# Performance work log

Hardware: AMD Instinct MI355X
Metric: run time of the kernel (lower is better)

The kernel has to match this reference:

```python
"""One inference step of a YOCO-style hybrid decoder trunk (DEPTH layers: DEPTH//2 RWKV-7 layers, then
DEPTH - DEPTH//2 sliding-window sink-attention layers that share ONE K/V), with 4-head memory
cross-attention inside every layer, run for a prompt group and a sample group with the same weights.

Inputs (float32 unless stated):
  x_prompt          (BATCH, SEQ, D_MODEL)         new prompts, positions 0..SEQ-1
  x_sample          (DEC_BATCH, DEC_SEQ, D_MODEL) new tokens at positions PAST_LEN..PAST_LEN+DEC_SEQ-1
  state_rwkv_shift  (N_A, DEC_BATCH, RWKV_COLS)   combined-projection row of position PAST_LEN-1 (token shift)
  state_rwkv_wkv    (N_A, DEC_BATCH, RWKV_HEADS, HEAD_DIM, HEAD_DIM)  RWKV-7 matrix state (value x key)
  cache_swa_k/v     (DEC_BATCH, min(WINDOW, PAST_LEN), SWA_KV_HEADS, HEAD_DIM)  last window rows of the shared K/V
  cache_mem_k/v     (DEPTH, DEC_BATCH, N_MEM, MEM_HEADS, HEAD_DIM)   per-layer memory keys / values
  mem_prompt        (BATCH, N_MEM, D_MODEL)       memory tokens of the prompt group
  followed by the weights.
Output tuple:
  (y_prompt (BATCH, SEQ, D_MODEL), y_sample (DEC_BATCH, DEC_SEQ, D_MODEL),
   p_rwkv_shift (N_A, BATCH, RWKV_COLS), p_rwkv_wkv (N_A, BATCH, RWKV_HEADS, HEAD_DIM, HEAD_DIM),
   p_swa_k, p_swa_v (BATCH, min(WINDOW, SEQ), SWA_KV_HEADS, HEAD_DIM),
   p_mem_k, p_mem_v (DEPTH, BATCH, N_MEM, MEM_HEADS, HEAD_DIM),
   s_rwkv_shift (N_A, DEC_BATCH, RWKV_COLS), s_rwkv_wkv (N_A, DEC_BATCH, RWKV_HEADS, HEAD_DIM, HEAD_DIM),
   s_swa_k, s_swa_v (DEC_BATCH, min(WINDOW, PAST_LEN), SWA_KV_HEADS, HEAD_DIM))
"""
import functools
import jax, jax.numpy as jnp
from jax import lax

D_MODEL = 1024
BATCH = 2
SEQ = 8192
DEPTH = 2
DEC_BATCH = 128
DEC_SEQ = 4
PAST_LEN = 16384

HEAD_DIM = 64
MIX_WIDTH = D_MODEL
MEM_HEADS = 4
MEM_WIDTH = MEM_HEADS * HEAD_DIM
MAIN_WIDTH = MIX_WIDTH - MEM_WIDTH
RWKV_HEADS = MAIN_WIDTH // HEAD_DIM
DECAY_LORA = 64
AAA_LORA = 64
GATE_LORA = 128
RWKV_COLS = 3 * MAIN_WIDTH + DECAY_LORA + AAA_LORA + GATE_LORA
A_IN_COLS = RWKV_COLS + MEM_WIDTH
SWA_Q_HEADS = MAIN_WIDTH // HEAD_DIM
SWA_KV_HEADS = 4
SWA_GROUP = SWA_Q_HEADS // SWA_KV_HEADS
KV_WIDTH = SWA_KV_HEADS * HEAD_DIM
WINDOW = 128
BLOCK = 128
N_MEM = 256
D_FF = 4 * D_MODEL
N_A = DEPTH // 2
N_B = DEPTH - N_A
ROPE_THETA = 10000.0
NORM_EPS = 1e-6
LNX_EPS = 6.4e-4
L2_EPS = 1e-12
ATTN_SCALE = HEAD_DIM ** -0.5


def rms_norm(x, g):
    xf = x.astype(jnp.float32)
    y = xf * lax.rsqrt(jnp.mean(xf * xf, axis=-1, keepdims=True) + NORM_EPS)
    return (y * g.astype(jnp.float32)).astype(x.dtype)


def rope(x, pos):
    half = HEAD_DIM // 2
    freqs = jnp.power(ROPE_THETA, -jnp.arange(half, dtype=jnp.float32) / half)
    ang = pos.astype(jnp.float32)[:, None] * freqs[None, :]
    cos, sin = jnp.cos(ang)[:, None, :], jnp.sin(ang)[:, None, :]
    xf = x.astype(jnp.float32)
    x1, x2 = xf[..., :half], xf[..., half:]
    return jnp.concatenate([x1 * cos - x2 * sin, x2 * cos + x1 * sin], axis=-1).astype(x.dtype)


def wkv_scan(r, w, k, v, a, b, S0):
    def step(S, inp):
        r_t, w_t, k_t, v_t, a_t, b_t = inp
        sa = jnp.einsum('bhij,bhj->bhi', S, a_t)
        S = S * w_t[:, :, None, :] + sa[..., None] * b_t[:, :, None, :] + v_t[..., None] * k_t[:, :, None, :]
        return S, jnp.einsum('bhij,bhj->bhi', S, r_t)
    xs = tuple(jnp.moveaxis(t, 1, 0) for t in (r, w, k, v, a, b))
    S, ys = lax.scan(step, S0, xs)
    return jnp.moveaxis(ys, 0, 1), S


def rwkv_time_mix(p, shift_prev, wkv_prev, mu, w_w2, w0, w_a2, a0, w_g2, k_k, k_a, r_k, lnx_w, lnx_b):
    B, T, _ = p.shape
    f32 = jnp.float32
    pf = p.astype(f32)
    prev = jnp.concatenate([shift_prev.astype(f32)[:, None], pf[:, :-1]], axis=1)
    ps = pf + (prev - pf) * mu.astype(f32)
    i1, i2, i3 = MAIN_WIDTH, 2 * MAIN_WIDTH, 3 * MAIN_WIDTH
    i4, i5 = i3 + DECAY_LORA, i3 + DECAY_LORA + AAA_LORA
    r, k, v, wd, ad, gd = jnp.split(ps, [i1, i2, i3, i4, i5], axis=-1)
    w_log = -jax.nn.softplus(-(w0.astype(f32) + jnp.tanh(wd) @ w_w2.astype(f32))) - 0.5
    decay = jnp.exp(-jnp.exp(w_log))
    a = jax.nn.sigmoid(a0.astype(f32) + ad @ w_a2.astype(f32))
    g = jax.nn.sigmoid(gd) @ w_g2.astype(f32)
    hs = lambda t: t.reshape(B, T, RWKV_HEADS, HEAD_DIM)
    kk = hs(k * k_k.astype(f32))
    kk = kk / jnp.maximum(jnp.linalg.norm(kk, axis=-1, keepdims=True), L2_EPS)
    k = k * (1.0 + (a - 1.0) * k_a.astype(f32))
    r_h, k_h, v_h, a_h = hs(r), hs(k), hs(v), hs(a)
    y, wkv = wkv_scan(r_h, hs(decay), k_h, v_h, -kk, kk * a_h, wkv_prev.astype(f32))
    mean = jnp.mean(y, axis=-1, keepdims=True)
    var = jnp.mean(jnp.square(y - mean), axis=-1, keepdims=True)
    y = ((y - mean) * lax.rsqrt(var + LNX_EPS)).reshape(B, T, MAIN_WIDTH) * lnx_w.astype(f32) + lnx_b.astype(f32)
    bonus = jnp.sum(r_h * k_h * r_k.astype(f32), axis=-1, keepdims=True) * v_h
    out = (y + bonus.reshape(B, T, MAIN_WIDTH)) * g
    return out.astype(p.dtype), p[:, -1], wkv.astype(wkv_prev.dtype)


def memory_kv(mem, g_norm, w_kv, g_knorm):
    B, M, _ = mem.shape
    kv = rms_norm(mem, g_norm) @ w_kv
    k = rms_norm(kv[..., :MEM_WIDTH].reshape(B, M, MEM_HEADS, HEAD_DIM), g_knorm)
    v = kv[..., MEM_WIDTH:].reshape(B, M, MEM_HEADS, HEAD_DIM)
    return k, v


def memory_attention(q, g_qnorm, mem_k, mem_v):
    B, T, _ = q.shape
    qh = rms_norm(q.reshape(B, T, MEM_HEADS, HEAD_DIM), g_qnorm)
    s = jnp.einsum('bthd,bmhd->bhtm', qh, mem_k, preferred_element_type=jnp.float32) * ATTN_SCALE
    p = jax.nn.softmax(s, axis=-1).astype(mem_v.dtype)
    return jnp.einsum('bhtm,bmhd->bthd', p, mem_v).reshape(B, T, MEM_WIDTH)


def sink_attention(q, k, v, mask, sinks):
    s = jnp.einsum('...qhgd,...khd->...hgqk', q, k, preferred_element_type=jnp.float32) * ATTN_SCALE
    s = jnp.where(mask[..., None, None, :, :], s, -jnp.inf)
    sink = sinks.astype(jnp.float32).reshape(SWA_KV_HEADS, SWA_GROUP, 1, 1)
    m = jnp.maximum(jnp.max(s, axis=-1, keepdims=True), sink)
    p = jnp.exp(s - m)
    p = p / (jnp.sum(p, axis=-1, keepdims=True) + jnp.exp(sink - m))
    return jnp.einsum('...hgqk,...khd->...qhgd', p.astype(v.dtype), v)


def swa_prompt_context(k, v):
    B, T = k.shape[:2]
    nb = T // BLOCK
    def band(t):
        tr = jnp.concatenate([jnp.zeros_like(t[:, :BLOCK]), t], axis=1)
        tr = tr.reshape(B, nb + 1, BLOCK, SWA_KV_HEADS, HEAD_DIM)
        return jnp.concatenate([tr[:, :-1], tr[:, 1:]], axis=2)
    kb, vb = band(k), band(v)
    blk = jnp.arange(nb)[:, None] * BLOCK
    qpos = blk + jnp.arange(BLOCK)[None, :]
    kpos = blk - BLOCK + jnp.arange(2 * BLOCK)[None, :]
    rel = qpos[:, :, None] - kpos[:, None, :]
    mask = (rel >= 0) & (rel < WINDOW) & (kpos[:, None, :] >= 0)
    def attend(q, sinks):
        qb = q.reshape(B, nb, BLOCK, SWA_KV_HEADS, SWA_GROUP, HEAD_DIM)
        return sink_attention(qb, kb, vb, mask, sinks).reshape(B, T, MAIN_WIDTH)
    win = min(WINDOW, T)
    return attend, k[:, T - win:], v[:, T - win:]


def swa_sample_context(k, v, k_buf, v_buf):
    B, T = k.shape[:2]
    W = k_buf.shape[1]
    kc = jnp.concatenate([k_buf.astype(k.dtype), k], axis=1)
    vc = jnp.concatenate([v_buf.astype(v.dtype), v], axis=1)
    qpos = PAST_LEN + jnp.arange(T)
    kpos = PAST_LEN - W + jnp.arange(W + T)
    rel = qpos[:, None] - kpos[None, :]
    mask = (rel >= 0) & (rel < WINDOW)
    def attend(q, sinks):
        qh = q.reshape(B, T, SWA_KV_HEADS, SWA_GROUP, HEAD_DIM)
        return sink_attention(qh, kc, vc, mask, sinks).reshape(B, T, MAIN_WIDTH)
    return attend, kc[:, T:], vc[:, T:]


def trunk(x, pos, mem_k, mem_v, shift0, wkv0, make_swa, *, norm_mix, norm_mlp, w_out, w_up, w_down,
          mem_qnorm, w_in_a, shift_mu, w_w2, w0, w_a2, a0, w_g2, k_k, k_a, r_k, lnx_w, lnx_b,
          w_in_b, swa_qnorm, sinks, kv_norm, w_kv, swa_knorm):
    B, T, _ = x.shape
    h = x
    new_shift, new_wkv = [], []
    attend = k_state = v_state = None
    for l in range(DEPTH):
        hn = rms_norm(h, norm_mix[l])
        if l < N_A:
            proj = hn @ w_in_a[l]
            main, sh, st = rwkv_time_mix(proj[..., :RWKV_COLS], shift0[l], wkv0[l], shift_mu[l], w_w2[l],
                                         w0[l], w_a2[l], a0[l], w_g2[l], k_k[l], k_a[l], r_k[l],
                                         lnx_w[l], lnx_b[l])
            new_shift.append(sh)
            new_wkv.append(st)
            q_mem = proj[..., RWKV_COLS:]
        else:
            j = l - N_A
            proj = hn @ w_in_b[j]
            q = rms_norm(proj[..., :MAIN_WIDTH].reshape(B, T, SWA_Q_HEADS, HEAD_DIM), swa_qnorm[j])
            main = attend(rope(q, pos), sinks[j])
            q_mem = proj[..., MAIN_WIDTH:]
        mem_o = memory_attention(q_mem, mem_qnorm[l], mem_k[l], mem_v[l])
        h = h + jnp.concatenate([main, mem_o], axis=-1) @ w_out[l]
        hn = rms_norm(h, norm_mlp[l])
        h = h + jnp.square(jax.nn.relu(hn @ w_up[l])) @ w_down[l]
        if l == N_A - 1:
            kv = rms_norm(h, kv_norm) @ w_kv
            k_sh = rope(rms_norm(kv[..., :KV_WIDTH].reshape(B, T, SWA_KV_HEADS, HEAD_DIM), swa_knorm), pos)
            v_sh = kv[..., KV_WIDTH:].reshape(B, T, SWA_KV_HEADS, HEAD_DIM)
            attend, k_state, v_state = make_swa(k_sh, v_sh)
    return h, jnp.stack(new_shift), jnp.stack(new_wkv), k_state, v_state


def setup_inputs(seed: int = 0) -> dict:
    key = jax.random.key(seed)
    ks = iter(jax.random.split(key, 48))
    def nrm(shape, scale=1.0):
        return jax.random.normal(next(ks), shape, jnp.float32) * scale
    def gain(shape):
        return 1.0 + nrm(shape, 0.05)
    def unif(shape, lo, hi):
        return jax.random.uniform(next(ks), shape, jnp.float32, lo, hi)
    win = min(WINDOW, PAST_LEN)
    return {
        "x_prompt": nrm((BATCH, SEQ, D_MODEL)),
        "x_sample": nrm((DEC_BATCH, DEC_SEQ, D_MODEL)),
        "state_rwkv_shift": nrm((N_A, DEC_BATCH, RWKV_COLS)),
        "state_rwkv_wkv": nrm((N_A, DEC_BATCH, RWKV_HEADS, HEAD_DIM, HEAD_DIM), 0.5),
        "cache_swa_k": nrm((DEC_BATCH, win, SWA_KV_HEADS, HEAD_DIM)),
        "cache_swa_v": nrm((DEC_BATCH, win, SWA_KV_HEADS, HEAD_DIM)),
        "cache_mem_k": nrm((DEPTH, DEC_BATCH, N_MEM, MEM_HEADS, HEAD_DIM)),
        "cache_mem_v": nrm((DEPTH, DEC_BATCH, N_MEM, MEM_HEADS, HEAD_DIM)),
        "mem_prompt": nrm((BATCH, N_MEM, D_MODEL)),
        "norm_mix": gain((DEPTH, D_MODEL)),
        "norm_mlp": gain((DEPTH, D_MODEL)),
        "w_out": nrm((DEPTH, MIX_WIDTH, D_MODEL), MIX_WIDTH ** -0.5),
        "w_up": nrm((DEPTH, D_MODEL, D_FF), D_MODEL ** -0.5),
        "w_down": nrm((DEPTH, D_FF, D_MODEL), D_FF ** -0.5),
        "mem_norm": gain((DEPTH, D_MODEL)),
        "w_mem_kv": nrm((DEPTH, D_MODEL, 2 * MEM_WIDTH), D_MODEL ** -0.5),
        "mem_qnorm": gain((DEPTH, HEAD_DIM)),
        "mem_knorm": gain((DEPTH, HEAD_DIM)),
        "w_in_a": nrm((N_A, D_MODEL, A_IN_COLS), D_MODEL ** -0.5),
        "shift_mu": unif((N_A, RWKV_COLS), 0.0, 1.0),
        "w_w2": nrm((N_A, DECAY_LORA, MAIN_WIDTH), 0.1),
        "w0": unif((N_A, MAIN_WIDTH), -6.5, -1.5),
        "w_a2": nrm((N_A, AAA_LORA, MAIN_WIDTH), AAA_LORA ** -0.5),
        "a0": nrm((N_A, MAIN_WIDTH), 0.1),
        "w_g2": nrm((N_A, GATE_LORA, MAIN_WIDTH), GATE_LORA ** -0.5),
        "k_k": 0.85 + nrm((N_A, MAIN_WIDTH), 0.05),
        "k_a": gain((N_A, MAIN_WIDTH)),
        "r_k": nrm((N_A, RWKV_HEADS, HEAD_DIM), 0.1),
        "lnx_w": gain((N_A, MAIN_WIDTH)),
        "lnx_b": nrm((N_A, MAIN_WIDTH), 0.02),
        "w_in_b": nrm((N_B, D_MODEL, MIX_WIDTH), D_MODEL ** -0.5),
        "swa_qnorm": gain((N_B, HEAD_DIM)),
        "sinks": nrm((N_B, SWA_Q_HEADS)),
        "kv_norm": gain((D_MODEL,)),
        "w_kv": nrm((D_MODEL, 2 * KV_WIDTH), D_MODEL ** -0.5),
        "swa_knorm": gain((HEAD_DIM,)),
    }


def reference(x_prompt, x_sample, state_rwkv_shift, state_rwkv_wkv, cache_swa_k, cache_swa_v,
              cache_mem_k, cache_mem_v, mem_prompt,
              norm_mix, norm_mlp, w_out, w_up, w_down, mem_norm, w_mem_kv, mem_qnorm, mem_knorm,
              w_in_a, shift_mu, w_w2, w0, w_a2, a0, w_g2, k_k, k_a, r_k, lnx_w, lnx_b,
              w_in_b, swa_qnorm, sinks, kv_norm, w_kv, swa_knorm):
    run = functools.partial(
        trunk, norm_mix=norm_mix, norm_mlp=norm_mlp, w_out=w_out, w_up=w_up, w_down=w_down,
        mem_qnorm=mem_qnorm, w_in_a=w_in_a, shift_mu=shift_mu, w_w2=w_w2, w0=w0, w_a2=w_a2, a0=a0,
        w_g2=w_g2, k_k=k_k, k_a=k_a, r_k=r_k, lnx_w=lnx_w, lnx_b=lnx_b, w_in_b=w_in_b,
        swa_qnorm=swa_qnorm, sinks=sinks, kv_norm=kv_norm, w_kv=w_kv, swa_knorm=swa_knorm)

    B, T, _ = x_prompt.shape
    mem_kv_p = [memory_kv(mem_prompt, mem_norm[l], w_mem_kv[l], mem_knorm[l]) for l in range(DEPTH)]
    p_mem_k = jnp.stack([kv[0] for kv in mem_kv_p])
    p_mem_v = jnp.stack([kv[1] for kv in mem_kv_p])
    shift0 = jnp.zeros((N_A, B, RWKV_COLS), x_prompt.dtype)
    wkv0 = jnp.zeros((N_A, B, RWKV_HEADS, HEAD_DIM, HEAD_DIM), x_prompt.dtype)
    y_prompt, p_shift, p_wkv, p_swa_k, p_swa_v = run(
        x_prompt, jnp.arange(T), p_mem_k, p_mem_v, shift0, wkv0, swa_prompt_context)

    Ts = x_sample.shape[1]
    sample_ctx = functools.partial(swa_sample_context, k_buf=cache_swa_k, v_buf=cache_swa_v)
    y_sample, s_shift, s_wkv, s_swa_k, s_swa_v = run(
        x_sample, PAST_LEN + jnp.arange(Ts), cache_mem_k, cache_mem_v, state_rwkv_shift, state_rwkv_wkv,
        sample_ctx)

    return (y_prompt, y_sample, p_shift, p_wkv, p_swa_k, p_swa_v, p_mem_k, p_mem_v,
            s_shift, s_wkv, s_swa_k, s_swa_v)
```

## Files before the change

kernel.hip:

```cpp
#include <hip/hip_runtime.h>
#include <cstdio>
#include <cstdint>
namespace pg8 {
#define PG8_LAS __attribute__((address_space(3)))
typedef unsigned short bf16_t;
typedef short bf16x8 __attribute__((ext_vector_type(8)));
typedef float f32x4 __attribute__((ext_vector_type(4)));
typedef unsigned u32x4 __attribute__((ext_vector_type(4)));
constexpr int BM = 256, BK = 64, HALF = 128, HTB = HALF * BK * 2  , STAGE_BYTES = 8 * HTB, NXCD = 8, WGM = 8;

__host__ __device__ __forceinline__ int lds_byte(int r, int c) { const int st = (r >> 4) * 2 + (c >> 5), rr = r & 15, cc = c & 31, ob = rr * 64 + cc * 2; return st * 1024 + (ob ^ (((ob >> 9) & 1) << 5)); }
__host__ __device__ __forceinline__ void stage_rc(int b, int& R, int& C) { const int st = b / 1024, sb = b % 1024, swz = sb ^ (((sb >> 9) & 1) << 5); R = (st >> 1) * 16 + swz / 64; C = (st & 1) * 32 + (swz % 64) / 2; }
__host__ __device__ __forceinline__ int perm32(int rho) { const int n = rho >> 4, i = rho & 15; return 8 * (i >> 2) + 4 * n + (i & 3); }

struct Unit { int pm, pn, kt0, nt; };
struct Gemm { const bf16_t* A; const bf16_t* Bt; int M, N, K; };

struct StaticOrder {
    int nM, nN, nwg, G, c, ntf;
    __host__ __device__ void init(int M, int N, int G_, int c_, int K_) { nM = M / BM; nN = N / BM; nwg = nM * nN; G = G_; c = c_; ntf = K_ / BK; }
    __host__ __device__ bool next(int i, Unit& u) const {
        const long L = (long)i * G + c; if (L >= nwg) return false;
        int wgid = (int)L; { const int q = nwg / NXCD, r = nwg % NXCD, xcd = wgid % NXCD, off = wgid / NXCD; wgid = (xcd < r ? xcd * (q + 1) : r * (q + 1) + (xcd - r) * q) + off; }
        const int nig = WGM * nN, gid = wgid / nig, fm = gid * WGM, gsz = (nM - fm) < WGM ? (nM - fm) : WGM;
        u.pm = fm + ((wgid % nig) % gsz); u.pn = (wgid % nig) / gsz; u.kt0 = 0; u.nt = ntf; return true;
    }
    __device__ __forceinline__ void a_ready(const Unit&) const {}
    __device__ __forceinline__ void done(const Unit&) const {}
};
struct TailOrder {
    StaticOrder P; int S, ntf;
    __host__ __device__ void init(int G_, int c_, int K_, int S_) { P.init(64 * BM, 4 * BM, G_, c_, K_); S = S_; ntf = K_ / BK; }
    __host__ __device__ bool next(int i, Unit& u) const {
        const long L = (long)i * P.G + P.c; if (L >= 256 + 8 * S) return false;
        const int Li = (int)L; const bool prm = Li < 256;
        const int w0 = prm ? Li : 0, wg = (w0 % NXCD) * (256 / NXCD) + w0 / NXCD, nig = WGM * 4, gid = wg / nig, fm = gid * WGM;
        const int pmP = fm + ((wg % nig) % WGM), pnP = (wg % nig) / WGM;
        const int Ls = prm ? 0 : Li - 256, tile = Ls / S, sl = Ls % S, nts = ntf / S;
        u.pm = prm ? pmP : 64 + (tile >> 2); u.pn = prm ? pnP : (tile & 3); u.nt = prm ? ntf : nts; u.kt0 = prm ? 0 : sl * nts; return true;
    }
    __device__ __forceinline__ void a_ready(const Unit&) const {}
    __device__ __forceinline__ void done(const Unit&) const {}
};


typedef float f32x2_t __attribute__((ext_vector_type(2))); typedef __bf16 bf16x2_t __attribute__((ext_vector_type(2)));
__device__ __forceinline__ unsigned cvt_pk_bf16(float lo, float hi) { f32x2_t v = {lo, hi}; bf16x2_t b = __builtin_convertvector(v, bf16x2_t); return __builtin_bit_cast(unsigned, b); }
__device__ __forceinline__ u32x4 pack8(f32x4 v0, f32x4 v1) { u32x4 w; w.x = cvt_pk_bf16(v0[0], v0[1]); w.y = cvt_pk_bf16(v0[2], v0[3]); w.z = cvt_pk_bf16(v1[0], v1[1]); w.w = cvt_pk_bf16(v1[2], v1[3]); return w; }

template <int M> __device__ __forceinline__ float swz_xor(float v) { return __int_as_float(__builtin_amdgcn_ds_swizzle(__float_as_int(v), (M << 10) | 0x1f)); }
__device__ __forceinline__ float add_x32(float v) { auto r = __builtin_amdgcn_permlane32_swap(__float_as_uint(v), __float_as_uint(v), false, false); return __uint_as_float(r[0]) + __uint_as_float(r[1]); }
__device__ __forceinline__ float max_x32(float v) { auto r = __builtin_amdgcn_permlane32_swap(__float_as_uint(v), __float_as_uint(v), false, false); return fmaxf(__uint_as_float(r[0]), __uint_as_float(r[1])); }
__device__ __forceinline__ float add_x16(float v) { return v + swz_xor<16>(v); }
__device__ __forceinline__ float hsum4(f32x4 a) { return (a[0] + a[1]) + (a[2] + a[3]); }
__device__ __forceinline__ float row_rstd(const float* ssq, int row) {
    const f32x4* p = (const f32x4*)(ssq + (size_t)row * 16);
    const f32x4 a = p[0], b = p[1], c = p[2], d = p[3];
    const float s = (hsum4(a) + hsum4(b)) + (hsum4(c) + hsum4(d));
    return rsqrtf(s * (1.0f / 1024.0f) + 1e-6f);
}
template <int ACT> struct EpiScaleBf16 {
    static constexpr bool PERM = true, AFTER_DRAIN = false;
    bf16_t* O; int ldc; const float* ssq;
    __device__ __forceinline__ void operator()(const f32x4 (&acc)[2][2][4][2], const Unit& u, int wr, int wc, int fr_, int fq_) const {
        int fr = fr_, fq = fq_; asm volatile("" : "+v"(fr), "+v"(fq));
        const int row0 = u.pm * BM + wr * 64 + fr, col0 = u.pn * BM + wc * 32 + 8 * fq;
#pragma unroll
        for (int ai = 0; ai < 2; ++ai)
#pragma unroll
            for (int m = 0; m < 4; ++m) { const int row = row0 + ai * HALF + m * 16; const float rs = row_rstd(ssq, row); bf16_t* rowp = O + (size_t)row * ldc + col0;
#pragma unroll
                for (int bj = 0; bj < 2; ++bj) { f32x4 v0 = acc[ai][bj][m][0] * rs, v1 = acc[ai][bj][m][1] * rs;
                    if (ACT == 1) {
#pragma unroll
                        for (int e = 0; e < 4; ++e) { const float a = fmaxf(v0[e], 0.f), b = fmaxf(v1[e], 0.f); v0[e] = a * a; v1[e] = b * b; } }
                    *(u32x4*)(rowp + bj * HALF) = pack8(v0, v1); } }
    }
};
struct EpiResid {
    static constexpr bool PERM = true, AFTER_DRAIN = false;
    const float* base; const float* base2; int split; float* out; bf16_t* hb; float* ssq_out; float* slab; int S;
    __device__ __forceinline__ void operator()(const f32x4 (&acc)[2][2][4][2], const Unit& u, int wr, int wc, int fr_, int fq_) const {
        int fr = fr_, fq = fq_; asm volatile("" : "+v"(fr), "+v"(fq));
        if (slab && u.pm >= 64) {
            float* sp = slab + ((size_t)((((u.pm - 64) << 2) + u.pn) * S + u.kt0 / u.nt) << 16) + (size_t)(wr * 64 + fr) * 256 + wc * 32 + 8 * fq;
#pragma unroll
            for (int ai = 0; ai < 2; ++ai)
#pragma unroll
                for (int m = 0; m < 4; ++m)
#pragma unroll
                    for (int bj = 0; bj < 2; ++bj) { float* p = sp + (size_t)(ai * HALF + m * 16) * 256 + bj * HALF; *(f32x4*)p = acc[ai][bj][m][0]; *(f32x4*)(p + 4) = acc[ai][bj][m][1]; }
            return;
        }
        const int row0 = u.pm * BM + wr * 64 + fr, col0 = u.pn * BM + wc * 32 + 8 * fq;
#pragma unroll
        for (int ai = 0; ai < 2; ++ai)
#pragma unroll
            for (int m = 0; m < 4; ++m) { const int row = row0 + ai * HALF + m * 16;
                const float* bp = (row < split ? base + (size_t)row * 1024 : base2 + (size_t)(row - split) * 1024) + col0;
                float* op = out + (size_t)row * 1024 + col0; float ss = 0.f;
#pragma unroll
                for (int bj = 0; bj < 2; ++bj) { const f32x4 b0 = *(const f32x4*)(bp + bj * HALF), b1 = *(const f32x4*)(bp + bj * HALF + 4);
                    const f32x4 h0 = b0 + acc[ai][bj][m][0], h1 = b1 + acc[ai][bj][m][1];
                    *(f32x4*)(op + bj * HALF) = h0; *(f32x4*)(op + bj * HALF + 4) = h1;
                    if (hb) *(u32x4*)(hb + (size_t)row * 1024 + col0 + bj * HALF) = pack8(h0, h1);
                    ss += hsum4(h0 * h0) + hsum4(h1 * h1); }
                if (ssq_out) { ss = add_x16(ss); ss = add_x32(ss); if (fq == 0) ssq_out[(size_t)row * 16 + u.pn * 4 + wc] = ss; }
                if (m & 1) asm volatile("" ::: "memory"); }
    }
};
template <class Epi, class Sched, bool ALIGN_EPI = false, bool SP2 = false>
__device__ __forceinline__ void gemm_phase(PG8_LAS unsigned char* lds, const Gemm g, const Sched& S, const Epi& E, int wid_in, int lane_in) {
    const int wid = wid_in, lane = lane_in, tid = wid * 64 + lane, wr = wid >> 2, wc = wid & 3, fr = lane & 15, fq = lane >> 4;
    const int K = g.K;
    unsigned voffA[2], voffB[2];
#pragma unroll
    for (int i = 0; i < 2; ++i) { int R, C; stage_rc(tid * 16 + i * 8192, R, C); const int Rb = Epi::PERM ? ((R & ~31) + perm32(R & 31)) : R;
        voffA[i] = (unsigned)(R * K + C) * 2u; voffB[i] = (unsigned)(Rb * K + C) * 2u; }
    const size_t kstep = (size_t)(BK * 2);
    const size_t hstep = (size_t)HALF * K * 2;
    const size_t tstep = 2 * hstep;
    const unsigned ldsw = (unsigned)wid * 1024u;
    const int aoff = lds_byte(wr * 64 + fr, fq * 8), boff = lds_byte(wc * 32 + fr, fq * 8);
#define PG8_SA(b, h) (((b) * 2 + (h)) * HTB)
#define PG8_SB(b, h) ((4 + (b) * 2 + (h)) * HTB)
#define PG8_STAGE(bufoff, gbase, voff) do { _Pragma("unroll") for (int _i = 0; _i < 2; ++_i) \
        __builtin_amdgcn_global_load_lds((const unsigned*)((const char*)(gbase) + (voff)[_i]), (PG8_LAS unsigned*)(lds + (bufoff) + ldsw + _i * 8192), 16, 0, 0); } while (0)
#define PG8_LDA(dst, b, h) do { _Pragma("unroll") for (int m = 0; m < 4; ++m) _Pragma("unroll") for (int k = 0; k < 2; ++k) dst[m][k] = *(const PG8_LAS bf16x8*)(lds + PG8_SA(b, h) + aoff + m * 2048 + k * 1024); } while (0)
#define PG8_LDB(dst, b, h) do { _Pragma("unroll") for (int n = 0; n < 2; ++n) _Pragma("unroll") for (int k = 0; k < 2; ++k) dst[n][k] = *(const PG8_LAS bf16x8*)(lds + PG8_SB(b, h) + boff + n * 2048 + k * 1024); } while (0)
#define PG8_MMA(ai, bj, At, Bt) do { __builtin_amdgcn_s_setprio(1); _Pragma("unroll") for (int m = 0; m < 4; ++m) _Pragma("unroll") for (int n = 0; n < 2; ++n) _Pragma("unroll") for (int k = 0; k < 2; ++k) \
        acc[ai][bj][m][n] = __builtin_amdgcn_mfma_f32_16x16x32_bf16(Bt[n][k], At[m][k], acc[ai][bj][m][n], 0, 0, 0); __builtin_amdgcn_s_setprio(0); } while (0)
#define PG8_WAIT_V(n) asm volatile("s_waitcnt vmcnt(" #n ")" ::: "memory")
#define PG8_WAIT_L(n) asm volatile("s_waitcnt lgkmcnt(" #n ")" ::: "memory")
#define PG8_BAR __builtin_amdgcn_s_barrier()
#define PG8_SCHED __builtin_amdgcn_sched_barrier(0)
    Unit cur, nxt; int ui = 0;
    if (!S.next(0, cur)) return;
    f32x4 acc[2][2][4][2];
#pragma unroll
    for (int a = 0; a < 2; ++a)
#pragma unroll
        for (int b = 0; b < 2; ++b)
#pragma unroll
            for (int m = 0; m < 4; ++m)
#pragma unroll
                for (int n = 0; n < 2; ++n) acc[a][b][m][n] = (f32x4){0.f, 0.f, 0.f, 0.f};
    bf16x8 At[4][2], B0[2][2], B1[2][2];
    const char* cA = (const char*)g.A + (size_t)cur.pm * tstep + (size_t)cur.kt0 * kstep; const char* cB = (const char*)g.Bt + (size_t)cur.pn * tstep + (size_t)cur.kt0 * kstep;
    S.a_ready(cur);
    if constexpr (SP2) {
        PG8_STAGE(PG8_SB(0, 0), cB, voffB); PG8_STAGE(PG8_SB(0, 1), cB + hstep, voffB); PG8_STAGE(PG8_SA(0, 0), cA, voffA); PG8_STAGE(PG8_SA(0, 1), cA + hstep, voffA);
        if (wr == 1) PG8_BAR;
        PG8_WAIT_V(2); PG8_BAR;
        PG8_STAGE(PG8_SB(1, 0), cB + kstep, voffB); PG8_STAGE(PG8_SA(1, 0), cA + kstep, voffA); PG8_STAGE(PG8_SB(1, 1), cB + hstep + kstep, voffB);
        PG8_WAIT_V(6); PG8_BAR;
    } else {
        PG8_STAGE(PG8_SB(0, 0), cB, voffB); PG8_STAGE(PG8_SA(0, 0), cA, voffA); PG8_STAGE(PG8_SB(0, 1), cB + hstep, voffB); PG8_STAGE(PG8_SA(0, 1), cA + hstep, voffA);
        if (wr == 1) PG8_BAR;
        PG8_WAIT_V(4); PG8_BAR;
        PG8_STAGE(PG8_SB(1, 0), cB + kstep, voffB); PG8_STAGE(PG8_SA(1, 0), cA + kstep, voffA); PG8_STAGE(PG8_SB(1, 1), cB + hstep + kstep, voffB);
        PG8_WAIT_V(6); PG8_BAR;
    }
    for (;;) {
        const bool has_next = S.next(ui + 1, nxt);
        const char* nA = has_next ? (const char*)g.A + (size_t)nxt.pm * tstep + (size_t)nxt.kt0 * kstep : cA; const char* nB = has_next ? (const char*)g.Bt + (size_t)nxt.pn * tstep + (size_t)nxt.kt0 * kstep : cB;
        const int nt = cur.nt;
        for (int t = 0; t < nt; t += 2) {
            const bool last = (t == nt - 2);
            const char* a1 = cA + (size_t)(t + 1) * kstep;
            const char* a2 = last ? nA : cA + (size_t)(t + 2) * kstep; const char* b2 = last ? nB : cB + (size_t)(t + 2) * kstep;
            const char* a3 = a2 + kstep; const char* b3 = b2 + kstep;
            if (last && has_next) S.a_ready(nxt);
            if constexpr (SP2) {
            PG8_LDB(B0, 0, 0); PG8_LDB(B1, 0, 1); PG8_SCHED; PG8_LDA(At, 0, 0); PG8_STAGE(PG8_SA(1, 1), a1 + hstep, voffA);
            PG8_WAIT_V(8); PG8_WAIT_L(0); PG8_BAR; PG8_MMA(0, 0, At, B0); PG8_MMA(0, 1, At, B1); PG8_BAR; PG8_SCHED;
            PG8_LDA(At, 0, 1); PG8_STAGE(PG8_SB(0, 0), b2, voffB); PG8_STAGE(PG8_SB(0, 1), b2 + hstep, voffB); PG8_STAGE(PG8_SA(0, 0), a2, voffA);
            PG8_WAIT_V(8); PG8_WAIT_L(0); PG8_BAR; PG8_MMA(1, 0, At, B0); PG8_MMA(1, 1, At, B1); PG8_BAR; PG8_SCHED;
            PG8_LDB(B0, 1, 0); PG8_LDB(B1, 1, 1); PG8_SCHED; PG8_LDA(At, 1, 0); PG8_STAGE(PG8_SA(0, 1), a2 + hstep, voffA);
            PG8_WAIT_V(8); PG8_WAIT_L(0); PG8_BAR; PG8_MMA(0, 0, At, B0); PG8_MMA(0, 1, At, B1); PG8_BAR; PG8_SCHED;
            PG8_LDA(At, 1, 1); PG8_STAGE(PG8_SB(1, 0), b3, voffB); PG8_STAGE(PG8_SB(1, 1), b3 + hstep, voffB); PG8_STAGE(PG8_SA(1, 0), a3, voffA);
            PG8_WAIT_V(8); PG8_WAIT_L(0); PG8_BAR; PG8_MMA(1, 0, At, B0); PG8_MMA(1, 1, At, B1); PG8_BAR; PG8_SCHED;
            } else {
            PG8_LDB(B0, 0, 0); PG8_SCHED; PG8_LDA(At, 0, 0); PG8_STAGE(PG8_SA(1, 1), a1 + hstep, voffA);
            PG8_WAIT_L(8); PG8_BAR; PG8_WAIT_L(0); PG8_MMA(0, 0, At, B0); PG8_BAR; PG8_SCHED;
            PG8_LDB(B1, 0, 1); PG8_STAGE(PG8_SB(0, 0), b2, voffB);
            PG8_BAR; PG8_WAIT_L(0); PG8_MMA(0, 1, At, B1); PG8_BAR;
            PG8_LDA(At, 0, 1); PG8_STAGE(PG8_SA(0, 0), a2, voffA);
            PG8_BAR; PG8_WAIT_L(0); PG8_MMA(1, 0, At, B0); PG8_BAR; PG8_SCHED;
            PG8_STAGE(PG8_SB(0, 1), b2 + hstep, voffB);
            PG8_WAIT_V(6); PG8_BAR; PG8_MMA(1, 1, At, B1); PG8_BAR;
            PG8_LDB(B0, 1, 0); PG8_SCHED; PG8_LDA(At, 1, 0); PG8_STAGE(PG8_SA(0, 1), a2 + hstep, voffA);
            PG8_WAIT_L(8); PG8_BAR; PG8_WAIT_L(0); PG8_MMA(0, 0, At, B0); PG8_BAR; PG8_SCHED;
            PG8_LDB(B1, 1, 1); PG8_STAGE(PG8_SB(1, 0), b3, voffB);
            PG8_BAR; PG8_WAIT_L(0); PG8_MMA(0, 1, At, B1); PG8_BAR;
            PG8_LDA(At, 1, 1); PG8_STAGE(PG8_SA(1, 0), a3, voffA);
            PG8_BAR; PG8_WAIT_L(0); PG8_MMA(1, 0, At, B0); PG8_BAR; PG8_SCHED;
            PG8_STAGE(PG8_SB(1, 1), b3 + hstep, voffB);
            PG8_WAIT_V(6); PG8_BAR; PG8_MMA(1, 1, At, B1); PG8_BAR;
            }
        }
        if constexpr (ALIGN_EPI) { if (wr == 0) PG8_BAR; }
        if constexpr (!Epi::AFTER_DRAIN) { E(acc, cur, wr, wc, fr, fq); S.done(cur); }
        if (!has_next) break;
#pragma unroll
        for (int a = 0; a < 2; ++a)
#pragma unroll
            for (int b = 0; b < 2; ++b)
#pragma unroll
                for (int m = 0; m < 4; ++m)
#pragma unroll
                    for (int n = 0; n < 2; ++n) acc[a][b][m][n] = (f32x4){0.f, 0.f, 0.f, 0.f};
        cur = nxt; cA = nA; cB = nB; ++ui;
        if constexpr (ALIGN_EPI) { if (wr == 1) PG8_BAR; }
    }
    PG8_WAIT_V(0);
    if constexpr (!ALIGN_EPI) { if (wr == 0) PG8_BAR; }
    PG8_BAR;
    if constexpr (Epi::AFTER_DRAIN) { E.fused(acc, cur, wr, wc, fr, fq, lds, wid, lane); S.done(cur); }
#undef PG8_SA
#undef PG8_SB
#undef PG8_STAGE
#undef PG8_LDA
#undef PG8_LDB
#undef PG8_MMA
#undef PG8_WAIT_V
#undef PG8_WAIT_L
#undef PG8_BAR
#undef PG8_SCHED
}
}

constexpr int NWAVES = 8;
#ifndef MK_ONE_LAUNCH
#define MK_ONE_LAUNCH 1
#endif
constexpr int DM = 1024, RP = 16384  , RS = 512  , R = RP + RS, T = 8192, NB = 2, SB = 128, ST = 4;
constexpr int NCOLA = 2816, RWKV_COLS = 2560, NH = 12, HD = 64, FF = 4096, NCOLB = 1536, NMEM = 256;
constexpr int NCHUNK = RP / 64  , NUNIT = NCHUNK * NH  ;
constexpr float C2Q = 0.125f * 1.4426950408889634f;
constexpr float LOG2E = 1.4426950408889634f;
enum { I_XP = 0, I_XS, I_SSHIFT, I_SWKV, I_CSK, I_CSV, I_CMK, I_CMV, I_MEMP, I_NMIX, I_NMLP, I_WOUT, I_WUP, I_WDN, I_MNORM, I_WMKV, I_MQN, I_MKN,
       I_WINA, I_MU, I_WW2, I_W0, I_WA2, I_A0, I_WG2, I_KK, I_KA, I_RK, I_LNW, I_LNB, I_WINB, I_QN, I_SINKS, I_KVN, I_WKV, I_KN, N_IN };
constexpr size_t O_Y = 0, O_PSHIFT = (size_t)R * DM, O_PWKV = O_PSHIFT + 2 * RWKV_COLS, O_PSK = O_PWKV + 2 * 12 * 4096, O_PSV = O_PSK + 2 * 128 * 256,
                 O_PMK = O_PSV + 2 * 128 * 256, O_PMV = O_PMK + 2 * 2 * 256 * 256, O_SSHIFT = O_PMV + 2 * 2 * 256 * 256, O_SWKV = O_SSHIFT + (size_t)SB * RWKV_COLS,
                 O_SSK = O_SWKV + (size_t)SB * 12 * 4096, O_SSV = O_SSK + (size_t)SB * 128 * 256, O_END = O_SSV + (size_t)SB * 128 * 256;
constexpr size_t al256(size_t x) { return (x + 255) & ~(size_t)255; }
constexpr size_t WS_CTL = 0, CTL_ZERO_BYTES = 1u << 20;
constexpr size_t WS_WA = CTL_ZERO_BYTES;
constexpr size_t WS_WOUT = WS_WA + (size_t)NCOLA * DM * 2;
constexpr size_t WS_WUP = WS_WOUT + (size_t)2 * DM * DM * 2;
constexpr size_t WS_WDN = WS_WUP + (size_t)2 * FF * DM * 2;
constexpr size_t WS_WB = WS_WDN + (size_t)2 * FF * DM * 2;
constexpr size_t WS_WM = WS_WB + (size_t)NCOLB * DM * 2;
constexpr size_t WS_WW2 = WS_WM + (size_t)DM * DM * 2;
constexpr size_t WS_WA2 = WS_WW2 + (size_t)768 * 64 * 2;
constexpr size_t WS_WG2 = WS_WA2 + (size_t)768 * 64 * 2;
constexpr size_t WS_ROPE = WS_WG2 + (size_t)768 * 128 * 2;
constexpr size_t WS_SSQ = al256(WS_ROPE + (size_t)8196 * 64 * 4);
constexpr size_t WS_SSQM = WS_SSQ + (size_t)R * 16 * 4;
constexpr size_t WS_MB = WS_SSQM + (size_t)512 * 16 * 4;
constexpr size_t WS_MK = WS_MB + (size_t)512 * DM * 2;
constexpr size_t WS_MVT = WS_MK + (size_t)2 * 2 * 4 * 256 * 64 * 2;
constexpr size_t WS_HB = WS_MVT + (size_t)2 * 2 * 4 * 256 * 64 * 2;
constexpr size_t WS_MIX = WS_HB + (size_t)R * DM * 2;
constexpr size_t WS_BIG = WS_MIX + (size_t)R * DM * 2;
constexpr size_t WS_PROJ = WS_BIG;
constexpr size_t WS_REC = WS_PROJ + (size_t)R * NCOLA * 2;
constexpr size_t REC_BYTES = 5 * 8192;
constexpr size_t WS_END0 = WS_REC + (size_t)NUNIT * REC_BYTES;
constexpr size_t WS_H = WS_BIG;
constexpr size_t WS_END1 = WS_H + (size_t)R * FF * 2;
constexpr size_t WS_SLAB = WS_BIG + ((size_t)160 << 20);
constexpr int S_K1 = 4, S_K4 = 16;
constexpr size_t WS_Q1 = WS_BIG;
constexpr size_t WS_K1 = WS_Q1 + (size_t)R * DM * 2;
constexpr size_t WS_V1 = WS_K1 + (size_t)R * 256 * 2;
constexpr size_t WS_VT1 = WS_V1 + (size_t)R * 256 * 2;
constexpr size_t WS_END = WS_END0 > WS_END1 ? WS_END0 : WS_END1;
static_assert(WS_VT1 + (size_t)2 * 4 * 64 * 8192 * 2 <= WS_END && WS_END1 <= WS_SLAB && WS_SLAB + ((size_t)32 << 20) <= WS_END, "ws map");
constexpr int CW_BAR = 4096;
constexpr int RING_OFF = 0, RING_BYTES = 131072, PREP_HALF = 73728, LDSCTL_OFF = 147456, MISC_OFF = LDSCTL_OFF + 320, WTOT_OFF = LDSCTL_OFF + 1024, LDS_BYTES = LDSCTL_OFF + 4096;

#define GAS __attribute__((address_space(1)))
#define LAS __attribute__((address_space(3)))
typedef unsigned short bf16;
typedef unsigned v4u __attribute__((ext_vector_type(4)));
typedef unsigned v2u __attribute__((ext_vector_type(2)));
typedef float f32x4 __attribute__((ext_vector_type(4)));
typedef float f32x16 __attribute__((ext_vector_type(16)));
typedef short bf16x8 __attribute__((ext_vector_type(8)));
typedef short bf16x4 __attribute__((ext_vector_type(4)));
typedef GAS unsigned gu32;
#define RLX_AGENT __ATOMIC_RELAXED, __HIP_MEMORY_SCOPE_AGENT
#define LDS_WAIT() asm volatile("s_waitcnt lgkmcnt(0)" ::: "memory")
#define VM_WAIT() asm volatile("s_waitcnt vmcnt(0)" ::: "memory")
using pg8::cvt_pk_bf16;
__device__ __forceinline__ int mk_lane() { int l; asm volatile("v_mbcnt_lo_u32_b32 %0, -1, 0\n\tv_mbcnt_hi_u32_b32 %0, -1, %0" : "=v"(l)); return l; }
__device__ __forceinline__ float bf2f(unsigned v) { return __uint_as_float(v << 16); }
__device__ __forceinline__ float bflo(unsigned w) { return __uint_as_float(w << 16); }
__device__ __forceinline__ float bfhi(unsigned w) { return __uint_as_float(w & 0xffff0000u); }
__device__ __forceinline__ bf16 f2bf(float f) { return (bf16)(cvt_pk_bf16(f, 0.f) & 0xffffu); }
__device__ __forceinline__ v2u pack4(f32x4 v) { v2u w; w.x = cvt_pk_bf16(v[0], v[1]); w.y = cvt_pk_bf16(v[2], v[3]); return w; }
__device__ __forceinline__ f32x4 unpack4(v2u w) { return (f32x4){bflo(w.x), bfhi(w.x), bflo(w.y), bfhi(w.y)}; }
__device__ __forceinline__ f32x4 mfma16(bf16x8 a, bf16x8 b, f32x4 c) { return __builtin_amdgcn_mfma_f32_16x16x32_bf16(a, b, c, 0, 0, 0); }
__device__ __forceinline__ f32x16 mfma32(bf16x8 a, bf16x8 b, f32x16 c) { return __builtin_amdgcn_mfma_f32_32x32x16_bf16(a, b, c, 0, 0, 0); }
using pg8::swz_xor; using pg8::add_x32; using pg8::max_x32; using pg8::add_x16;
__device__ __forceinline__ float sum16(float v) { v += swz_xor<1>(v); v += swz_xor<2>(v); v += swz_xor<4>(v); v += swz_xor<8>(v); return v; }
__device__ __forceinline__ float wave_sum(float v) { v = sum16(v); v = add_x16(v); return add_x32(v); }
__device__ __forceinline__ float wave_max(float v) { v = fmaxf(v, swz_xor<1>(v)); v = fmaxf(v, swz_xor<2>(v)); v = fmaxf(v, swz_xor<4>(v)); v = fmaxf(v, swz_xor<8>(v)); v = fmaxf(v, swz_xor<16>(v)); return max_x32(v); }
__device__ __forceinline__ float fsigmoid(float x) { return 1.0f / (1.0f + __expf(-x)); }
__device__ __forceinline__ float ftanh(float x) { const float e = __expf(2.0f * x); return 1.0f - 2.0f / (e + 1.0f); }
namespace pg8 {
__device__ __forceinline__ void head_norm(f32x4 (&x)[2][2], const float* gain, int fq) {
    float ss = 0.f;
#pragma unroll
    for (int bj = 0; bj < 2; ++bj)
#pragma unroll
        for (int n = 0; n < 2; ++n) ss += hsum4(x[bj][n] * x[bj][n]);
    ss = add_x16(ss); ss = add_x32(ss);
    const float rs = rsqrtf(ss * (1.0f / 64.0f) + 1e-6f);
#pragma unroll
    for (int bj = 0; bj < 2; ++bj)
#pragma unroll
        for (int n = 0; n < 2; ++n) { const f32x4 g = *(const f32x4*)(gain + 32 * bj + 8 * fq + 4 * n); x[bj][n] = x[bj][n] * rs * g; }
}
__device__ __forceinline__ void head_rope(f32x4 (&x)[2][2], const float* cs  , int fq) {
#pragma unroll
    for (int n = 0; n < 2; ++n) { const f32x4 t0 = *(const f32x4*)(cs + 2 * (8 * fq + 4 * n)), t1 = *(const f32x4*)(cs + 2 * (8 * fq + 4 * n) + 4);
        const f32x4 cc = {t0[0], t0[2], t1[0], t1[2]}, sn = {t0[1], t0[3], t1[1], t1[3]};
        const f32x4 x1 = x[0][n], x2 = x[1][n]; x[0][n] = x1 * cc - x2 * sn; x[1][n] = x2 * cc + x1 * sn; }
}
struct EpiL1 {
    static constexpr bool PERM = true, AFTER_DRAIN = false;
    unsigned char* ws; float* outp; const float* g_q; const float* g_mq; const float* g_k;
    __device__ __forceinline__ void operator()(const f32x4 (&acc)[2][2][4][2], const Unit& u, int wr, int wc, int fr_, int fq_) const {
        int fr = fr_, fq = fq_; asm volatile("" : "+v"(fr), "+v"(fq));
        const float* ssq = (const float*)(ws + WS_SSQ); const float* rope = (const float*)(ws + WS_ROPE); const float c2 = C2Q;
        bf16_t* Q1 = (bf16_t*)(ws + WS_Q1); bf16_t* K1 = (bf16_t*)(ws + WS_K1); bf16_t* V1 = (bf16_t*)(ws + WS_V1); bf16_t* VT1 = (bf16_t*)(ws + WS_VT1);
        float* p_k = outp + O_PSK; float* p_v = outp + O_PSV; float* s_k = outp + O_SSK; float* s_v = outp + O_SSV;
        const int H = u.pn * 4 + wc, row0 = u.pm * BM + wr * 64 + fr;
#pragma unroll
        for (int ai = 0; ai < 2; ++ai)
#pragma unroll
            for (int m = 0; m < 4; ++m) { const int row = row0 + ai * HALF + m * 16; const float rs = row_rstd(ssq, row);
                const int pidx = row < 16384 ? (row & 8191) : 8192 + ((row - 16384) & 3);
                f32x4 x[2][2];
#pragma unroll
                for (int bj = 0; bj < 2; ++bj)
#pragma unroll
                    for (int n = 0; n < 2; ++n) x[bj][n] = acc[ai][bj][m][n] * rs;
                if (H < 16) {
                    head_norm(x, H < 12 ? g_q : g_mq, fq);
                    if (H < 12) head_rope(x, rope + (size_t)pidx * 64, fq);
#pragma unroll
                    for (int bj = 0; bj < 2; ++bj) *(u32x4*)(Q1 + (size_t)row * 1024 + H * 64 + 32 * bj + 8 * fq) = pack8(x[bj][0] * c2, x[bj][1] * c2);
                } else {
                    const int kh = (H - 16) & 3; const bool isk = H < 20;
                    if (isk) { head_norm(x, g_k, fq); head_rope(x, rope + (size_t)pidx * 64, fq); }
                    bf16_t* dst = isk ? K1 : V1;
#pragma unroll
                    for (int bj = 0; bj < 2; ++bj) *(u32x4*)(dst + (size_t)row * 256 + kh * 64 + 32 * bj + 8 * fq) = pack8(x[bj][0], x[bj][1]);
                    if (!isk && row < 16384) {
                        const int b = row >> 13, t = row & 8191;
#pragma unroll
                        for (int bj = 0; bj < 2; ++bj)
#pragma unroll
                            for (int n = 0; n < 2; ++n)
#pragma unroll
                                for (int e = 0; e < 4; ++e) { const int d = 32 * bj + 8 * fq + 4 * n + e; VT1[((size_t)(b * 4 + kh) * 64 + d) * 8192 + t] = (bf16_t)(cvt_pk_bf16(x[bj][n][e], 0.f) & 0xffffu); } }
                    float* o = nullptr;
                    if (row < 16384) { const int b = row >> 13, t = row & 8191; if (t >= 8064) o = (isk ? p_k : p_v) + ((size_t)(b * 128 + (t - 8064)) * 4 + kh) * 64; }
                    else { const int b = (row - 16384) >> 2, i = (row - 16384) & 3; o = (isk ? s_k : s_v) + ((size_t)(b * 128 + 124 + i) * 4 + kh) * 64; }
                    if (o) {
#pragma unroll
                        for (int bj = 0; bj < 2; ++bj) { *(f32x4*)(o + 32 * bj + 8 * fq) = x[bj][0]; *(f32x4*)(o + 32 * bj + 8 * fq + 4) = x[bj][1]; } }
                }
                asm volatile("" ::: "memory");
            }
    }
};
struct EpiMemKV {
    static constexpr bool PERM = true, AFTER_DRAIN = false;
    unsigned char* ws; float* outp; const float* g_k  ;
    __device__ __forceinline__ void operator()(const f32x4 (&acc)[2][2][4][2], const Unit& u, int wr, int wc, int fr_, int fq_) const {
        int fr = fr_, fq = fq_; asm volatile("" : "+v"(fr), "+v"(fq));
        const float* ssq = (const float*)(ws + WS_SSQM); float* p_k = outp + O_PMK; float* p_v = outp + O_PMV; bf16_t* MK = (bf16_t*)(ws + WS_MK)  ; bf16_t* MVT = (bf16_t*)(ws + WS_MVT)  ;
        const int H = u.pn * 4 + wc, l = H >> 3, isv = (H >> 2) & 1, hh = H & 3, row0 = u.pm * BM + wr * 64 + fr;
#pragma unroll
        for (int ai = 0; ai < 2; ++ai)
#pragma unroll
            for (int m = 0; m < 4; ++m) { const int row = row0 + ai * HALF + m * 16; const float rs = row_rstd(ssq, row); const int b = row >> 8, mm = row & 255;
                f32x4 x[2][2];
#pragma unroll
                for (int bj = 0; bj < 2; ++bj)
#pragma unroll
                    for (int n = 0; n < 2; ++n) x[bj][n] = acc[ai][bj][m][n] * rs;
                if (!isv) head_norm(x, g_k + l * 64, fq);
                float* o = (isv ? p_v : p_k) + ((((size_t)l * 2 + b) * 256 + mm) * 4 + hh) * 64;
#pragma unroll
                for (int bj = 0; bj < 2; ++bj) { *(f32x4*)(o + 32 * bj + 8 * fq) = x[bj][0]; *(f32x4*)(o + 32 * bj + 8 * fq + 4) = x[bj][1]; }
                if (!isv) {
#pragma unroll
                    for (int bj = 0; bj < 2; ++bj) *(u32x4*)(MK + ((((size_t)l * 2 + b) * 4 + hh) * 256 + mm) * 64 + 32 * bj + 8 * fq) = pack8(x[bj][0], x[bj][1]);
                } else {
#pragma unroll
                    for (int bj = 0; bj < 2; ++bj)
#pragma unroll
                        for (int n = 0; n < 2; ++n)
#pragma unroll
                            for (int e = 0; e < 4; ++e) { const int d = 32 * bj + 8 * fq + 4 * n + e; MVT[((((size_t)l * 2 + b) * 4 + hh) * 64 + d) * 256 + mm] = (bf16_t)(cvt_pk_bf16(x[bj][n][e], 0.f) & 0xffffu); }
                }
                asm volatile("" ::: "memory");
            }
    }
};
}
#define XB_TMO      128
#define XB_XCNT(j)  (256  + 64 * (j))
#define XB_XSUB(j)  (1280 + 64 * (j))
#define XB_XGEN(j)  (2304 + 64 * (j))
#define XB_TOP      3328
#define XB_TOPGEN   3392
#define XCD_BAR_WORDS 3456
#define XB_SPIN_CAP (1u << 18)

__device__ __forceinline__ unsigned xb_ld(unsigned* p)              { return __hip_atomic_load(p, __ATOMIC_RELAXED, __HIP_MEMORY_SCOPE_AGENT); }
__device__ __forceinline__ unsigned xb_add(unsigned* p, unsigned v) { return __hip_atomic_fetch_add(p, v, __ATOMIC_RELAXED, __HIP_MEMORY_SCOPE_AGENT); }
__device__ __forceinline__ unsigned xb_xcc_id() { return (unsigned)__builtin_amdgcn_s_getreg((3 << 11) | 20) & 0xFu; }
#define XB_SPIN(cond, bar) do { unsigned _sp = 0; while (cond) { __builtin_amdgcn_s_sleep(1); \
    if ((++_sp & 255u) == 0u) { if (xb_ld(&(bar)[XB_TMO])) break; if (_sp > XB_SPIN_CAP) { atomicAdd(&(bar)[XB_TMO], 1u); break; } } } } while (0)

struct XcdBarrier {
    bool wave0;
    unsigned* bar; unsigned x;
    volatile LAS unsigned* st;
};

__device__ __forceinline__ XcdBarrier xcd_barrier_post(unsigned* bar, volatile LAS unsigned* st, bool wave0) {
    XcdBarrier b; b.wave0 = wave0; b.bar = bar; b.x = xb_xcc_id(); b.st = st;
    if (wave0 && mk_lane() == 0) (void)xb_add(&bar[XB_XCNT(b.x)], 1u);
    return b;
}
__device__ __forceinline__ void xcd_barrier_complete(unsigned* bar, unsigned x, unsigned& nloc, unsigned& nx) {
    const unsigned G = gridDim.x * gridDim.y * gridDim.z;
    unsigned sum, cnt, mine, sp = 0u;
    for (;;) {
        sum = 0u; cnt = 0u; mine = 0u;
#pragma unroll
        for (unsigned j = 0; j < 16; ++j) { const unsigned c = xb_ld(&bar[XB_XCNT(j)]); sum += c; cnt += (c > 0u) ? 1u : 0u; mine = (j == x) ? c : mine; }
        if (sum == G) break;
        __builtin_amdgcn_s_sleep(1);
        if ((++sp & 255u) == 0u) { if (xb_ld(&bar[XB_TMO])) break; if (sp > XB_SPIN_CAP) { atomicAdd(&bar[XB_TMO], 1u); break; } }
    }
    nloc = mine > 0u ? mine : 1u; nx = cnt > 0u ? cnt : 1u;
}

__device__ __forceinline__ void xcd_barrier(const XcdBarrier& b) {
    asm volatile("s_waitcnt vmcnt(0)" ::: "memory");
    __syncthreads();
    if (b.wave0 && mk_lane() == 0) {
        unsigned* bar = b.bar;
        __builtin_amdgcn_s_waitcnt(0);
        unsigned nloc = b.st[0], nx = b.st[1];
        if (nloc == 0u) { xcd_barrier_complete(bar, b.x, nloc, nx); b.st[0] = nloc; b.st[1] = nx; }
        const unsigned old = xb_add(&bar[XB_XSUB(b.x)], 1u);
        const unsigned gen = old / nloc;
        if (old + 1u == (gen + 1u) * nloc) {
            __builtin_amdgcn_fence(__ATOMIC_RELEASE, "agent");
            asm volatile("s_waitcnt vmcnt(0)" ::: "memory");
            const unsigned og = xb_add(&bar[XB_TOP], 1u);
            const unsigned tg = og / nx;
            if (og + 1u == (tg + 1u) * nx) xb_add(&bar[XB_TOPGEN], 1u);
            else XB_SPIN(xb_ld(&bar[XB_TOPGEN]) == tg, bar);
            __builtin_amdgcn_fence(__ATOMIC_ACQUIRE, "agent");
            xb_add(&bar[XB_XGEN(b.x)], 1u);
            asm volatile("s_waitcnt vmcnt(0)" ::: "memory");
        } else {
            XB_SPIN(xb_ld(&bar[XB_XGEN(b.x)]) == gen, bar);
            __builtin_amdgcn_fence(__ATOMIC_ACQUIRE, "agent");
            asm volatile("s_waitcnt vmcnt(0)" ::: "memory");
        }
    }
    __syncthreads();
}

struct Args { const float* in[N_IN]; float* out; unsigned char* ws; int ph_lo, ph_hi; };
struct Frame {
    LAS unsigned char* lds; unsigned char* lds_g;
    gu32* ctl;
    int tid, lane, wave, vcu, G;
    const float* const* in; float* out; unsigned char* ws;
};
__host__ __device__ __forceinline__ int wsig_inv(int nl) { return 128 * ((nl >> 5) & 1) + 32 * (nl >> 6) + (nl & 31); }

__device__ __forceinline__ void p0_transpose_item(const float* W, int K, int N, bf16* WT, int row_off, bool sig, const float* gain, LAS float* scr, int item, int lane) {
    const int nblk = N / 32, kb = item / nblk, nb = item % nblk, k0 = 64 * kb, n0 = 32 * nb;
    float tv[32];
#pragma unroll
    for (int i = 0; i < 32; ++i) { const int kk = 2 * i + (lane >> 5); tv[i] = W[(size_t)(k0 + kk) * N + n0 + (lane & 31)]; }
    if (gain) {
#pragma unroll
        for (int i = 0; i < 32; ++i) tv[i] *= gain[k0 + 2 * i + (lane >> 5)]; }
#pragma unroll
    for (int i = 0; i < 32; ++i) scr[(2 * i + (lane >> 5)) * 33 + (lane & 31)] = tv[i];
    LDS_WAIT(); asm volatile("" ::: "memory");
    const int c = lane & 7;
    int nbase = row_off + n0; if (sig) { const int ng = row_off + n0; nbase = (ng & ~255) + wsig_inv(ng & 255); }
#pragma unroll
    for (int j = 0; j < 4; ++j) { const int n = (lane >> 3) + 8 * j; const LAS float* s = scr + (8 * c) * 33 + n;
        v4u o; o.x = cvt_pk_bf16(s[0 * 33], s[1 * 33]); o.y = cvt_pk_bf16(s[2 * 33], s[3 * 33]); o.z = cvt_pk_bf16(s[4 * 33], s[5 * 33]); o.w = cvt_pk_bf16(s[6 * 33], s[7 * 33]);
        *(GAS v4u*)(WT + (size_t)(nbase + n) * K + k0 + 8 * c) = o; }
    LDS_WAIT(); asm volatile("" ::: "memory");
}
__device__ __forceinline__ void row_to_bf16_ssq(const float* xrow, bf16* orow, float* ssqrow, int lane) {
    const GAS f32x4* xr = (const GAS f32x4*)xrow + lane;
    f32x4 v[4]; float s = 0.f;
#pragma unroll
    for (int j = 0; j < 4; ++j) { v[j] = xr[64 * j]; s += (v[j].x * v[j].x + v[j].y * v[j].y) + (v[j].z * v[j].z + v[j].w * v[j].w); }
    s = wave_sum(s);
    GAS v2u* o8 = (GAS v2u*)orow + lane;
#pragma unroll
    for (int j = 0; j < 4; ++j) o8[64 * j] = pack4(v[j]);
    if (lane < 16) ssqrow[lane] = lane == 0 ? s : 0.f;
}
__device__ __forceinline__ void p0_prologue(Frame& F) {
    LAS float* scr = (LAS float*)(F.lds + RING_OFF + F.wave * 16384);
    const int gw = F.vcu * NWAVES + F.wave, NGW = F.G * NWAVES;
    unsigned char* ws = F.ws;
    int it = gw;
#define P0_JOB(Wp, K_, N_, WTp, roff, sg, gn) { const int ni = ((K_) / 64) * ((N_) / 32); for (; it < ni; it += NGW) p0_transpose_item((Wp), (K_), (N_), (WTp), (roff), (sg), (gn), scr, it, F.lane); it -= ni; }
    P0_JOB(F.in[I_WINA], DM, NCOLA, (bf16*)(ws + WS_WA), 0, false, F.in[I_NMIX]);
    P0_JOB(F.in[I_WOUT], DM, DM, (bf16*)(ws + WS_WOUT), 0, false, nullptr);
    P0_JOB(F.in[I_WOUT] + (size_t)DM * DM, DM, DM, (bf16*)(ws + WS_WOUT) + (size_t)DM * DM, 0, false, nullptr);
    P0_JOB(F.in[I_WUP], DM, FF, (bf16*)(ws + WS_WUP), 0, false, F.in[I_NMLP]);
    P0_JOB(F.in[I_WUP] + (size_t)DM * FF, DM, FF, (bf16*)(ws + WS_WUP) + (size_t)DM * FF, 0, false, F.in[I_NMLP] + DM);
    P0_JOB(F.in[I_WDN], FF, DM, (bf16*)(ws + WS_WDN), 0, false, nullptr);
    P0_JOB(F.in[I_WDN] + (size_t)DM * FF, FF, DM, (bf16*)(ws + WS_WDN) + (size_t)DM * FF, 0, false, nullptr);
    P0_JOB(F.in[I_WINB], DM, DM, (bf16*)(ws + WS_WB), 0, true, F.in[I_NMIX] + DM);
    P0_JOB(F.in[I_WKV], DM, 512, (bf16*)(ws + WS_WB), 1024, true, F.in[I_KVN]);
    P0_JOB(F.in[I_WMKV], DM, 512, (bf16*)(ws + WS_WM), 0, true, F.in[I_MNORM]);
    P0_JOB(F.in[I_WMKV] + (size_t)DM * 512, DM, 512, (bf16*)(ws + WS_WM), 512, true, F.in[I_MNORM] + DM);
    P0_JOB(F.in[I_WW2], 64, 768, (bf16*)(ws + WS_WW2), 0, false, nullptr);
    P0_JOB(F.in[I_WA2], 64, 768, (bf16*)(ws + WS_WA2), 0, false, nullptr);
    P0_JOB(F.in[I_WG2], 128, 768, (bf16*)(ws + WS_WG2), 0, false, nullptr);
#undef P0_JOB
    for (int m = gw; m < R; m += NGW) { const float* xr = m < RP ? F.in[I_XP] + (size_t)m * DM : F.in[I_XS] + (size_t)(m - RP) * DM;
        row_to_bf16_ssq(xr, (bf16*)(ws + WS_HB) + (size_t)m * DM, (float*)(ws + WS_SSQ) + (size_t)m * 16, F.lane); }
    for (int m = gw; m < 512; m += NGW) row_to_bf16_ssq(F.in[I_MEMP] + (size_t)m * DM, (bf16*)(ws + WS_MB) + (size_t)m * DM, (float*)(ws + WS_SSQM) + (size_t)m * 16, F.lane);
    { const int gt = F.vcu * NWAVES * 64 + F.tid, NGT = F.G * NWAVES * 64; float* rt = (float*)(ws + WS_ROPE);
      for (int i = gt; i < 8196 * 32; i += NGT) { const int p = i >> 5, f = i & 31; const float pos = (float)(p < 8192 ? p : 16384 + (p - 8192));
          double fq_ = 1.0; for (int k = 0; k < f; ++k) fq_ *= 0.74989420933245582730; const float ang = pos * (float)fq_; const double rev = (double)ang * 0.15915494309189535; const float fr = (float)(rev - floor(rev));
          rt[2 * i] = __builtin_amdgcn_cosf(fr); rt[2 * i + 1] = __builtin_amdgcn_sinf(fr); } }
    { const int gt = F.vcu * NWAVES * 64 + F.tid, NGT = F.G * NWAVES * 64; const int per = 124 * 256 / 4;
      for (int i = gt; i < SB * per; i += NGT) { const int b = i / per, r = i % per;
          ((GAS f32x4*)(F.out + O_SSK + (size_t)b * 128 * 256))[r] = ((const GAS f32x4*)(F.in[I_CSK] + (size_t)b * 128 * 256 + 4 * 256))[r];
          ((GAS f32x4*)(F.out + O_SSV + (size_t)b * 128 * 256))[r] = ((const GAS f32x4*)(F.in[I_CSV] + (size_t)b * 128 * 256 + 4 * 256))[r]; } }
}

__device__ __forceinline__ void finalize_sample(Frame& F, const float* base  , int S, bool want_hb) {
    const int gw = F.vcu * NWAVES + F.wave, NGW = F.G * NWAVES; const float* slab = (const float*)(F.ws + WS_SLAB);
    for (int rs = gw; rs < RS; rs += NGW) { const int row = RP + rs, tile0 = (rs >> 8) << 2, r = rs & 255; float ss = 0.f;
#pragma unroll
        for (int pn = 0; pn < 4; ++pn) { f32x4 h = *(const GAS f32x4*)(base + (size_t)rs * DM + pn * 256 + 4 * F.lane);
            for (int s = 0; s < S; ++s) h += *(const GAS f32x4*)(slab + ((size_t)((tile0 + pn) * S + s) << 16) + r * 256 + 4 * F.lane);
            *(GAS f32x4*)(F.out + O_Y + (size_t)row * DM + pn * 256 + 4 * F.lane) = h;
            if (want_hb) *(GAS v2u*)((bf16*)(F.ws + WS_HB) + (size_t)row * DM + pn * 256 + 4 * F.lane) = pack4(h);
            ss += (h[0] * h[0] + h[1] * h[1]) + (h[2] * h[2] + h[3] * h[3]); }
        if (want_hb) { ss = wave_sum(ss); if (F.lane < 16) ((float*)(F.ws + WS_SSQ))[(size_t)row * 16 + F.lane] = F.lane == 0 ? ss : 0.f; } }
}

constexpr int LSTR = 144, SLOT = 64 * LSTR;
__device__ __forceinline__ int rec_index(int chunk, int h) { return ((chunk >> 7) * NH + h) * 128 + (chunk & 127); }
constexpr int REC_PT = 0, REC_QS = 8192, REC_RY = 16384, REC_YL = 24576, REC_BV = 32768;
__device__ __forceinline__ bf16x8 lfrag(const LAS unsigned char* m, int row, int k) { return *(const LAS bf16x8*)(m + row * LSTR + k * 2); }
__device__ __forceinline__ void mm_strip(f32x4 (&acc)[4], const LAS unsigned char* X, const LAS unsigned char* Y, int w, int c, int g) {
#pragma unroll
    for (int ks = 0; ks < 2; ++ks) { const bf16x8 a = lfrag(X, 16 * w + c, 32 * ks + 8 * g);
#pragma unroll
        for (int n = 0; n < 4; ++n) acc[n] = mfma16(a, lfrag(Y, 16 * n + c, 32 * ks + 8 * g), acc[n]); }
}
__device__ __forceinline__ void mm_strip2(f32x4 (&acc0)[4], f32x4 (&acc1)[4], const LAS unsigned char* X, const LAS unsigned char* Y0, const LAS unsigned char* Y1, int w, int c, int g) {
#pragma unroll
    for (int ks = 0; ks < 2; ++ks) { const bf16x8 a = lfrag(X, 16 * w + c, 32 * ks + 8 * g);
#pragma unroll
        for (int n = 0; n < 4; ++n) { acc0[n] = mfma16(a, lfrag(Y0, 16 * n + c, 32 * ks + 8 * g), acc0[n]); acc1[n] = mfma16(a, lfrag(Y1, 16 * n + c, 32 * ks + 8 * g), acc1[n]); } }
}
__device__ __forceinline__ void zero4(f32x4 (&a)[4]) {
#pragma unroll
    for (int n = 0; n < 4; ++n) a[n] = (f32x4){0.f, 0.f, 0.f, 0.f};
}
__device__ __forceinline__ void st_T(LAS unsigned char* dest, const f32x4 (&acc)[4], int w, int c, int g) {
#pragma unroll
    for (int n = 0; n < 4; ++n) *(LAS v2u*)(dest + (16 * n + c) * LSTR + (16 * w + 4 * g) * 2) = pack4(acc[n]);
}
__device__ __forceinline__ void st_T_global(unsigned char* dest  , const f32x4 (&acc)[4], int w, int c, int g) {
#pragma unroll
    for (int n = 0; n < 4; ++n) *(GAS v2u*)(dest + (16 * n + c) * 128 + (16 * w + 4 * g) * 2) = pack4(acc[n]);
}
__device__ __forceinline__ void load_shift8(const bf16* cur, const bf16* prv, const float* mu, float (&o)[8]) {
    const v4u cw = *(const GAS v4u*)cur; v4u pw = {0u, 0u, 0u, 0u}; if (prv) pw = *(const GAS v4u*)prv;
    const f32x4 m0 = *(const GAS f32x4*)mu, m1 = *(const GAS f32x4*)(mu + 4);
    const float cf[8] = {bflo(cw.x), bfhi(cw.x), bflo(cw.y), bfhi(cw.y), bflo(cw.z), bfhi(cw.z), bflo(cw.w), bfhi(cw.w)};
    const float pf[8] = {bflo(pw.x), bfhi(pw.x), bflo(pw.y), bfhi(pw.y), bflo(pw.z), bfhi(pw.z), bflo(pw.w), bfhi(pw.w)};
    const float mf[8] = {m0[0], m0[1], m0[2], m0[3], m1[0], m1[1], m1[2], m1[3]};
#pragma unroll
    for (int i = 0; i < 8; ++i) o[i] = cf[i] + (pf[i] - cf[i]) * mf[i];
}
__device__ __forceinline__ bf16x8 pack_frag(const float (&v)[8]) {
    v4u w; w.x = cvt_pk_bf16(v[0], v[1]); w.y = cvt_pk_bf16(v[2], v[3]); w.z = cvt_pk_bf16(v[4], v[5]); w.w = cvt_pk_bf16(v[6], v[7]); return __builtin_bit_cast(bf16x8, w);
}

__device__ __forceinline__ void rwkv_prep_unit(Frame& F, int unit, LAS unsigned char* hb, LAS float* wtot, int stage_limit = 99) {
    int w_ = F.wave & 3, lane_ = F.lane; asm volatile("" : "+s"(w_), "+v"(lane_));
    const int w = w_, lane = lane_, g = lane >> 4, c = lane & 15;
    const int chunk = unit / NH, h = unit % NH, row0 = chunk * 64; const bool first = (chunk & 127) == 0;
    const bf16* proj = (const bf16*)(F.ws + WS_PROJ);
    unsigned char* rec = F.ws + WS_REC + (size_t)rec_index(chunk, h) * REC_BYTES;
    LAS unsigned char* const s0 = hb, * const s1 = hb + SLOT, * const s2 = hb + 2 * SLOT, * const s3 = hb + 3 * SLOT, * const s4 = hb + 4 * SLOT, * const s5 = hb + 5 * SLOT, * const s6 = hb + 6 * SLOT, * const s7 = hb + 7 * SLOT;
    f32x4 dw[4], da[4]; zero4(dw); zero4(da);
    {
        const int t = 16 * w + c; const bf16* cr = proj + (size_t)(row0 + t) * NCOLA; const bf16* pr = (first && t == 0) ? nullptr : cr - NCOLA;
        const bf16* Ww2 = (const bf16*)(F.ws + WS_WW2); const bf16* Wa2 = (const bf16*)(F.ws + WS_WA2);
#pragma unroll
        for (int ks = 0; ks < 2; ++ks) { const int l0 = 32 * ks + 8 * g; float x[8];
            load_shift8(cr + 2304 + l0, pr ? pr + 2304 + l0 : nullptr, F.in[I_MU] + 2304 + l0, x);
#pragma unroll
            for (int i = 0; i < 8; ++i) x[i] = ftanh(x[i]);
            const bf16x8 aw = pack_frag(x);
            load_shift8(cr + 2368 + l0, pr ? pr + 2368 + l0 : nullptr, F.in[I_MU] + 2368 + l0, x);
            const bf16x8 aa = pack_frag(x);
#pragma unroll
            for (int n = 0; n < 4; ++n) { const size_t wo = (size_t)(h * 64 + 16 * n + c) * 64 + l0;
                dw[n] = mfma16(aw, *(const GAS bf16x8*)(Ww2 + wo), dw[n]); da[n] = mfma16(aa, *(const GAS bf16x8*)(Wa2 + wo), da[n]); } }
    }
    f32x4 rt[4], kh[4], lw[4], at_[4], bt_[4], kt_[4], bh_[4], vv[4]; float gam[4]; float bon[4] = {0.f, 0.f, 0.f, 0.f}; float ssk[4] = {0.f, 0.f, 0.f, 0.f};
    f32x4 kkr[4], aa_[4], kp[4], rr[4];
    {
        float mur[4], muk[4], muv[4], w0[4], a0[4], kkc[4], kac[4], rkc[4];
#pragma unroll
        for (int n = 0; n < 4; ++n) { const int col = h * 64 + 16 * n + c; mur[n] = F.in[I_MU][col]; muk[n] = F.in[I_MU][768 + col]; muv[n] = F.in[I_MU][1536 + col];
            w0[n] = F.in[I_W0][col]; a0[n] = F.in[I_A0][col]; kkc[n] = F.in[I_KK][col]; kac[n] = F.in[I_KA][col]; rkc[n] = F.in[I_RK][col]; }
#pragma unroll
        for (int reg = 0; reg < 4; ++reg) { const int t = 16 * w + 4 * g + reg; const bool hp = !(first && t == 0);
            const GAS bf16* cr = (const GAS bf16*)(proj + (size_t)(row0 + t) * NCOLA + h * 64 + c); const GAS bf16* pr = hp ? cr - NCOLA : cr;
#pragma unroll
            for (int n = 0; n < 4; ++n) {
                const float r0 = bf2f(cr[16 * n]), k0 = bf2f(cr[16 * n + 768]), v0 = bf2f(cr[16 * n + 1536]);
                float r1 = bf2f(pr[16 * n]), k1 = bf2f(pr[16 * n + 768]), v1 = bf2f(pr[16 * n + 1536]);
                if (!hp) { r1 = 0.f; k1 = 0.f; v1 = 0.f; }
                const float r = r0 + (r1 - r0) * mur[n], k = k0 + (k1 - k0) * muk[n], v = v0 + (v1 - v0) * muv[n];
                const float y = -(w0[n] + dw[n][reg]);
                const float sp = fmaxf(y, 0.f) + __logf(1.0f + __expf(-fabsf(y)));
                lw[n][reg] = -__expf(-sp - 0.5f);
                const float a = fsigmoid(a0[n] + da[n][reg]);
                aa_[n][reg] = a; kkr[n][reg] = k * kkc[n]; kp[n][reg] = k * (1.0f + (a - 1.0f) * kac[n]); rr[n][reg] = r; vv[n][reg] = v;
                ssk[reg] += kkr[n][reg] * kkr[n][reg]; bon[reg] += r * kp[n][reg] * rkc[n]; }
            asm volatile("" ::: "memory"); }
    }
#pragma unroll
    for (int reg = 0; reg < 4; ++reg) { ssk[reg] = sum16(ssk[reg]); bon[reg] = sum16(bon[reg]); ssk[reg] = 1.0f / fmaxf(sqrtf(ssk[reg]), 1e-12f); }
    f32x4 Lc[4];
#pragma unroll
    for (int n = 0; n < 4; ++n) { f32x4 inc; inc[0] = lw[n][0]; inc[1] = inc[0] + lw[n][1]; inc[2] = inc[1] + lw[n][2]; inc[3] = inc[2] + lw[n][3];
        const float tot = inc[3]; const float t1 = __shfl(tot, (lane - 16) & 63), t2 = __shfl(tot, (lane - 32) & 63), t3 = __shfl(tot, (lane - 48) & 63);
        const float pre = (g >= 1 ? t1 : 0.f) + (g >= 2 ? t2 : 0.f) + (g >= 3 ? t3 : 0.f);
        Lc[n] = inc + pre; if (g == 3) wtot[w * 64 + 16 * n + c] = pre + tot; }
    __syncthreads();
#pragma unroll
    for (int n = 0; n < 4; ++n) { const int j = 16 * n + c; const float t0 = wtot[j], t1 = wtot[64 + j], t2 = wtot[128 + j], t3 = wtot[192 + j];
        const float base = (w >= 1 ? t0 : 0.f) + (w >= 2 ? t1 : 0.f) + (w >= 3 ? t2 : 0.f); const float LC = (t0 + t1) + (t2 + t3);
        gam[n] = __expf(LC);
#pragma unroll
        for (int reg = 0; reg < 4; ++reg) { const float L = Lc[n][reg] + base; const float eL = __expf(L), eLi = __expf(-L), eP = __expf(L - lw[n][reg]), eC = __expf(LC - L);
            const float kk = kkr[n][reg] * ssk[reg], bsc = kk * aa_[n][reg];
            at_[n][reg] = -kk * eP; rt[n][reg] = rr[n][reg] * eL; bt_[n][reg] = bsc * eLi; kt_[n][reg] = kp[n][reg] * eLi; bh_[n][reg] = bsc * eC; kh[n][reg] = kp[n][reg] * eC;
            const int t = 16 * w + 4 * g + reg;
            *(LAS bf16*)(s0 + t * LSTR + j * 2) = f2bf(at_[n][reg]); *(LAS bf16*)(s1 + t * LSTR + j * 2) = f2bf(bt_[n][reg]);
            *(LAS bf16*)(s2 + t * LSTR + j * 2) = f2bf(kt_[n][reg]); *(LAS bf16*)(s3 + t * LSTR + j * 2) = f2bf(rt[n][reg]); }
        *(LAS v2u*)(s4 + j * LSTR + (16 * w + 4 * g) * 2) = pack4(at_[n]); *(LAS v2u*)(s5 + j * LSTR + (16 * w + 4 * g) * 2) = pack4(bh_[n]); *(LAS v2u*)(s6 + j * LSTR + (16 * w + 4 * g) * 2) = pack4(vv[n]);
        f32x4 bv;
#pragma unroll
        for (int reg = 0; reg < 4; ++reg) bv[reg] = bon[reg] * vv[n][reg];
        *(GAS v2u*)(rec + REC_BV + ((w * 64 + lane) * 4 + n) * 8) = pack4(bv); }
    __syncthreads();
    if (stage_limit <= 3) return;
    f32x4 aN[4], aMk[4], aMbr[4], aMkr[4]; zero4(aN); zero4(aMk); zero4(aMbr); zero4(aMkr);
    mm_strip2(aN, aMk, s0, s1, s2, w, c, g);
    mm_strip(aMbr, s1, s3, w, c, g); mm_strip(aMkr, s2, s3, w, c, g);
#pragma unroll
    for (int n = 0; n < 4; ++n)
#pragma unroll
        for (int reg = 0; reg < 4; ++reg) { const int row = 16 * w + 4 * g + reg, col = 16 * n + c;
            if (!(col < row)) { aN[n][reg] = 0.f; aMk[n][reg] = 0.f; } if (!(row <= col)) { aMbr[n][reg] = 0.f; aMkr[n][reg] = 0.f; } }
    __syncthreads();
    LAS float* Nf = (LAS float*)s0;
#pragma unroll
    for (int n = 0; n < 4; ++n)
#pragma unroll
        for (int reg = 0; reg < 4; ++reg) Nf[(16 * w + 4 * g + reg) * 64 + 16 * n + c] = aN[n][reg];
    st_T(s2, aMk, w, c, g);
    st_T(s3, aMbr, w, c, g);
    __syncthreads();
    if (w == 0) {
        float col[64];
#pragma unroll
        for (int t = 0; t < 64; ++t) col[t] = 0.f;
#pragma unroll
        for (int t = 0; t < 64; ++t) { float pv[4] = {(t == lane) ? 1.0f : 0.0f, 0.f, 0.f, 0.f};
#pragma unroll
            for (int u4 = 0; u4 < (t + 3) / 4; ++u4) { const f32x4 nv = *(const LAS f32x4*)(Nf + t * 64 + 4 * u4);
#pragma unroll
                for (int e = 0; e < 4; ++e) if (4 * u4 + e < t) pv[e] = fmaf(nv[e], col[4 * u4 + e], pv[e]); }
            const float val = (pv[0] + pv[1]) + (pv[2] + pv[3]);
            col[t] = val; *(LAS bf16*)(s7 + t * LSTR + lane * 2) = f2bf(val); }
    }
    __syncthreads();
    if (stage_limit <= 5) return;
    { f32x4 aW[4], aNk[4]; zero4(aW); zero4(aNk); mm_strip2(aW, aNk, s7, s4, s2, w, c, g); st_T(s0, aW, w, c, g); st_T(s1, aNk, w, c, g); }
    __syncthreads();
    { f32x4 aP[4]; zero4(aP); mm_strip(aP, s0, s5, w, c, g);
#pragma unroll
      for (int n = 0; n < 4; ++n)
#pragma unroll
          for (int reg = 0; reg < 4; ++reg) if (n == w && c == 4 * g + reg) aP[n][reg] += gam[n];
#pragma unroll
      for (int n = 0; n < 4; ++n) *(GAS v2u*)(rec + REC_PT + ((n * 2 + (w >> 1)) * 64 + lane) * 16 + 8 * (w & 1)) = pack4(aP[n]); }
    { f32x4 aZq[4], aZy[4]; zero4(aZq); zero4(aZy); mm_strip2(aZq, aZy, s1, s5, s3, w, c, g);
#pragma unroll
      for (int n = 0; n < 4; ++n) { aZq[n] += kh[n]; aZy[n] += aMkr[n]; }
      f32x4 aRy[4]; zero4(aRy); mm_strip(aRy, s3, s0, w, c, g);
#pragma unroll
      for (int n = 0; n < 4; ++n)
#pragma unroll
          for (int reg = 0; reg < 4; ++reg) *(GAS bf16*)(rec + REC_RY + ((w * 2 + (n >> 1)) * 64 + 16 * (2 * (n & 1) + (c >> 3)) + 4 * g + reg) * 16 + 2 * (c & 7)) = f2bf(aRy[n][reg] + rt[n][reg]);
      st_T(s4, aZq, w, c, g);
      st_T(s7, aZy, w, c, g); }
    __syncthreads();
    { f32x4 aQ[4], aY[4]; zero4(aQ); zero4(aY); mm_strip(aQ, s4, s6, w, c, g); mm_strip(aY, s7, s6, w, c, g);
#pragma unroll
      for (int n = 0; n < 4; ++n) { *(GAS v2u*)(rec + REC_QS + ((n * 64 + lane) * 4 + w) * 8) = pack4(aQ[n]);
                                    *(GAS v2u*)(rec + REC_YL + ((w * 64 + lane) * 4 + n) * 8) = pack4(aY[n]); } }
}

__device__ __forceinline__ float rdlane(float v, int l) { return __int_as_float(__builtin_amdgcn_readlane(__float_as_int(v), l)); }
__device__ __forceinline__ void rwkv_sample_task(Frame& F, int task) {
    int lane_ = F.lane; asm volatile("" : "+v"(lane_)); const int lane = lane_;
    const int b = task / NH, h = task % NH, col = h * 64 + lane;
    const bf16* proj = (const bf16*)(F.ws + WS_PROJ);
    const float* sh = F.in[I_SSHIFT] + (size_t)b * RWKV_COLS;
    const float* mu = F.in[I_MU];
    float S[64];
    { const GAS f32x4* sp = (const GAS f32x4*)(F.in[I_SWKV] + (((size_t)b * NH + h) * 64 + lane) * 64);
#pragma unroll
      for (int q = 0; q < 16; ++q) { const f32x4 v = sp[q]; S[4 * q] = v[0]; S[4 * q + 1] = v[1]; S[4 * q + 2] = v[2]; S[4 * q + 3] = v[3]; } }
    const float w0 = F.in[I_W0][col], a0 = F.in[I_A0][col], kkc = F.in[I_KK][col], kac = F.in[I_KA][col], rkc = F.in[I_RK][col], lnw = F.in[I_LNW][col], lnb = F.in[I_LNB][col];
    float rr[ST], kq[ST], vq[ST], twd[ST], adv[ST], gd0[ST], gd1[ST];
#pragma unroll
    for (int i = 0; i < ST; ++i) { const int row = RP + b * ST + i; const bf16* cr = proj + (size_t)row * NCOLA;
#define SHIFTED(cc) ({ const float p_ = bf2f(cr[(cc)]); const float q_ = (i == 0) ? sh[(cc)] : bf2f(cr[(cc) - NCOLA]); p_ + (q_ - p_) * mu[(cc)]; })
        rr[i] = SHIFTED(col); kq[i] = SHIFTED(768 + col); vq[i] = SHIFTED(1536 + col);
        twd[i] = ftanh(SHIFTED(2304 + lane)); adv[i] = SHIFTED(2368 + lane); gd0[i] = fsigmoid(SHIFTED(2432 + lane)); gd1[i] = fsigmoid(SHIFTED(2496 + lane));
#undef SHIFTED
    }
    float dwv[ST] = {0.f, 0.f, 0.f, 0.f}, dav[ST] = {0.f, 0.f, 0.f, 0.f}, ggv[ST] = {0.f, 0.f, 0.f, 0.f};
    { const GAS float* W2 = (const GAS float*)(F.in[I_WW2] + col); const GAS float* A2 = (const GAS float*)(F.in[I_WA2] + col); const GAS float* G2 = (const GAS float*)(F.in[I_WG2] + col);
#pragma unroll 16
      for (int l = 0; l < 64; ++l) { const float w2 = W2[0], a2 = A2[0], g2a = G2[0], g2b = G2[64 * 768]; W2 += 768; A2 += 768; G2 += 768;
#pragma unroll
          for (int i = 0; i < ST; ++i) { dwv[i] = fmaf(rdlane(twd[i], l), w2, dwv[i]); dav[i] = fmaf(rdlane(adv[i], l), a2, dav[i]); ggv[i] = fmaf(rdlane(gd0[i], l), g2a, ggv[i]); ggv[i] = fmaf(rdlane(gd1[i], l), g2b, ggv[i]); } } }
#pragma unroll
    for (int i = 0; i < ST; ++i) {
        const int row = RP + b * ST + i;
        const float r = rr[i], k = kq[i], v = vq[i], dw = dwv[i], da = dav[i], gg = ggv[i];
        const float y0 = -(w0 + dw); const float sp = fmaxf(y0, 0.f) + __logf(1.0f + __expf(-fabsf(y0)));
        const float wdec = __expf(-__expf(-sp - 0.5f));
        const float a = fsigmoid(a0 + da);
        const float kkr = k * kkc; const float nrm = fmaxf(sqrtf(wave_sum(kkr * kkr)), 1e-12f); const float kk = kkr / nrm;
        const float kp = k * (1.0f + (a - 1.0f) * kac);
        const float asc = -kk, bsc = kk * a;
        const float bonus = wave_sum(r * kp * rkc);
        float sa = 0.f;
#pragma unroll
        for (int j = 0; j < 64; ++j) sa = fmaf(S[j], rdlane(asc, j), sa);
        const float vi = v;
        float y = 0.f;
#pragma unroll
        for (int j = 0; j < 64; ++j) { const float wj = rdlane(wdec, j), bj = rdlane(bsc, j), kj = rdlane(kp, j), rj = rdlane(r, j);
            S[j] = fmaf(S[j], wj, fmaf(sa, bj, vi * kj)); y = fmaf(S[j], rj, y); }
        const float mean = wave_sum(y) * (1.0f / 64.0f); const float dy = y - mean; const float var = wave_sum(dy * dy) * (1.0f / 64.0f);
        const float o = (dy * rsqrtf(var + 6.4e-4f) * lnw + lnb + bonus * vi) * gg;
        ((bf16*)(F.ws + WS_MIX))[(size_t)row * DM + col] = f2bf(o);
        asm volatile("" ::: "memory");
    }
    { GAS f32x4* sp = (GAS f32x4*)(F.out + O_SWKV + (((size_t)b * NH + h) * 64 + lane) * 64);
#pragma unroll
      for (int q = 0; q < 16; ++q) sp[q] = (f32x4){S[4 * q], S[4 * q + 1], S[4 * q + 2], S[4 * q + 3]}; }
    if (h == 0) { const bf16* lr = proj + (size_t)(RP + b * ST + ST - 1) * NCOLA; float* o = F.out + O_SSHIFT + (size_t)b * RWKV_COLS;
        for (int q = lane; q < RWKV_COLS; q += 64) o[q] = bf2f(lr[q]); }
}

__device__ __forceinline__ void rwkv_scan_chain(Frame& F, int bh, int w) {
    int lane_ = F.lane; asm volatile("" : "+v"(lane_)); const int lane = lane_, g = lane >> 4, c = lane & 15; const int b = bh / NH, h = bh % NH;
    f32x4 acc[4]; zero4(acc);
    const int vrow = 16 * w + c;
    auto recp = [&](int cc) -> unsigned char* { return F.ws + WS_REC + (size_t)((b * NH + h) * 128 + cc) * REC_BYTES; };
    constexpr int DPF = 4;
    bf16x8 pa[DPF][4][2]; v4u qa[DPF][2];
#define SCAN_LOAD(d, cc_) do { const unsigned char* rp_ = recp(cc_); \
        qa[d][0] = *(const GAS v4u*)(rp_ + REC_QS + (w * 64 + lane) * 32); qa[d][1] = *(const GAS v4u*)(rp_ + REC_QS + (w * 64 + lane) * 32 + 16); \
        _Pragma("unroll") for (int mt = 0; mt < 4; ++mt) _Pragma("unroll") for (int ks = 0; ks < 2; ++ks) pa[d][mt][ks] = *(const GAS bf16x8*)(rp_ + REC_PT + ((mt * 2 + ks) * 64 + lane) * 16); } while (0)
#pragma unroll
    for (int d = 0; d < DPF; ++d) SCAN_LOAD(d, d);
    for (int cc0 = 0; cc0 < 128; cc0 += DPF) {
#pragma unroll
        for (int d = 0; d < DPF; ++d) { const int cc = cc0 + d;
            unsigned char* sp_ = F.ws + WS_HB + (size_t)((b * NH + h) * 128 + cc) * 8192;
            v2u sb[4]; f32x4 nacc[4];
#pragma unroll
            for (int mt = 0; mt < 4; ++mt) sb[mt] = pack4(acc[mt]);
            nacc[0] = unpack4((v2u){qa[d][0].x, qa[d][0].y}); nacc[1] = unpack4((v2u){qa[d][0].z, qa[d][0].w}); nacc[2] = unpack4((v2u){qa[d][1].x, qa[d][1].y}); nacc[3] = unpack4((v2u){qa[d][1].z, qa[d][1].w});
#pragma unroll
            for (int mt = 0; mt < 4; ++mt) *(GAS v2u*)(sp_ + ((w * 2 + (mt >> 1)) * 64 + 16 * (2 * (mt & 1) + (g >> 1)) + c) * 16 + 8 * (g & 1)) = sb[mt];
            bf16x8 bf[2];
#pragma unroll
            for (int ks = 0; ks < 2; ++ks) { v4u t; t.x = sb[2 * ks].x; t.y = sb[2 * ks].y; t.z = sb[2 * ks + 1].x; t.w = sb[2 * ks + 1].y; bf[ks] = __builtin_bit_cast(bf16x8, t); }
#pragma unroll
            for (int mt = 0; mt < 4; ++mt) { nacc[mt] = mfma16(pa[d][mt][0], bf[0], nacc[mt]); nacc[mt] = mfma16(pa[d][mt][1], bf[1], nacc[mt]); acc[mt] = nacc[mt]; }
            if (cc + DPF < 128) SCAN_LOAD(d, cc + DPF);
        }
    }
#undef SCAN_LOAD
    float* o = F.out + O_PWKV + (((size_t)b * NH + h) * 64 + vrow) * 64;
#pragma unroll
    for (int mt = 0; mt < 4; ++mt) *(GAS f32x4*)(o + 16 * mt + 4 * g) = acc[mt];
}

__device__ __forceinline__ void rwkv_yout_item(Frame& F, int item) {
    int lane_ = F.lane; asm volatile("" : "+v"(lane_)); const int lane = lane_, g = lane >> 4, c = lane & 15; const int unit = item >> 2, w = item & 3;
    const int chunk = unit / NH, h = unit % NH, row0 = chunk * 64; const bool first = (chunk & 127) == 0;
    const unsigned char* rec = F.ws + WS_REC + (size_t)rec_index(chunk, h) * REC_BYTES; const unsigned char* srec = F.ws + WS_HB + (size_t)rec_index(chunk, h) * 8192;
    const bf16* proj = (const bf16*)(F.ws + WS_PROJ);
    f32x4 y[4], gt[4]; zero4(gt);
    { const v4u y01 = *(const GAS v4u*)(rec + REC_YL + (w * 64 + lane) * 32), y23 = *(const GAS v4u*)(rec + REC_YL + (w * 64 + lane) * 32 + 16);
      y[0] = unpack4((v2u){y01.x, y01.y}); y[1] = unpack4((v2u){y01.z, y01.w}); y[2] = unpack4((v2u){y23.x, y23.y}); y[3] = unpack4((v2u){y23.z, y23.w}); }
#pragma unroll
    for (int ks = 0; ks < 2; ++ks) { const bf16x8 a = *(const GAS bf16x8*)(rec + REC_RY + ((w * 2 + ks) * 64 + lane) * 16);
#pragma unroll
        for (int n = 0; n < 4; ++n) y[n] = mfma16(a, *(const GAS bf16x8*)(srec + ((n * 2 + ks) * 64 + lane) * 16), y[n]); }
    { const int t = 16 * w + c; const bf16* cr = proj + (size_t)(row0 + t) * NCOLA; const bf16* pr = (first && t == 0) ? nullptr : cr - NCOLA; const bf16* Wg2 = (const bf16*)(F.ws + WS_WG2);
#pragma unroll
      for (int ks = 0; ks < 4; ++ks) { const int l0 = 32 * ks + 8 * g; float x[8]; load_shift8(cr + 2432 + l0, pr ? pr + 2432 + l0 : nullptr, F.in[I_MU] + 2432 + l0, x);
#pragma unroll
          for (int i = 0; i < 8; ++i) x[i] = fsigmoid(x[i]);
          const bf16x8 ag = pack_frag(x);
#pragma unroll
          for (int n = 0; n < 4; ++n) gt[n] = mfma16(ag, *(const GAS bf16x8*)(Wg2 + (size_t)(h * 64 + 16 * n + c) * 128 + l0), gt[n]); } }
    float mean[4], rstd[4];
#pragma unroll
    for (int reg = 0; reg < 4; ++reg) { float s = (y[0][reg] + y[1][reg]) + (y[2][reg] + y[3][reg]); s = sum16(s); mean[reg] = s * (1.0f / 64.0f);
        float q = 0.f;
#pragma unroll
        for (int n = 0; n < 4; ++n) { const float d = y[n][reg] - mean[reg]; q += d * d; }
        q = sum16(q); rstd[reg] = rsqrtf(q * (1.0f / 64.0f) + 6.4e-4f); }
    bf16* mix = (bf16*)(F.ws + WS_MIX);
#pragma unroll
    for (int n = 0; n < 4; ++n) { const int col = h * 64 + 16 * n + c; const float lnw = F.in[I_LNW][col], lnb = F.in[I_LNB][col];
        const f32x4 bv = unpack4(*(const GAS v2u*)(rec + REC_BV + ((w * 64 + lane) * 4 + n) * 8));
#pragma unroll
        for (int reg = 0; reg < 4; ++reg) { const float o = ((y[n][reg] - mean[reg]) * rstd[reg] * lnw + lnb + bv[reg]) * gt[n][reg];
            mix[(size_t)(row0 + 16 * w + 4 * g + reg) * DM + col] = f2bf(o); } }
}

__device__ __forceinline__ int crow32(int r, int hi) { return (r & 3) + 8 * (r >> 2) + 4 * hi; }
template <bool MASKED, int GB>
__device__ __forceinline__ void flash32(const bf16x8 (&qf)[4], const bf16* Kp, int kstr, const bf16* VTp, int vstr, int kb_lo, int nblk, int qpos, float m0, float l0,
                                        f32x16& o0, f32x16& o1, float& lsum, int lane) {
    const int r32 = lane & 31, hh = lane >> 5;
    float m = m0, l = hh == 0 ? l0 : 0.f;
#pragma unroll
    for (int r = 0; r < 16; ++r) { o0[r] = 0.f; o1[r] = 0.f; }
    for (int b0 = 0; b0 < nblk; b0 += GB) {
        bf16x8 kf[GB][4]; v2u vf[GB][2][2][2];
#pragma unroll
        for (int i = 0; i < GB; ++i) if (b0 + i < nblk) { const int kb = kb_lo + 32 * (b0 + i);
#pragma unroll
            for (int ks = 0; ks < 4; ++ks) kf[i][ks] = *(const GAS bf16x8*)(Kp + (size_t)(kb + r32) * kstr + 16 * ks + 8 * hh);
#pragma unroll
            for (int s2 = 0; s2 < 2; ++s2)
#pragma unroll
                for (int dt = 0; dt < 2; ++dt) { const bf16* vp = VTp + (size_t)(32 * dt + r32) * vstr + kb + 16 * s2 + 4 * hh; vf[i][s2][dt][0] = *(const GAS v2u*)vp; vf[i][s2][dt][1] = *(const GAS v2u*)(vp + 8); } }
#pragma unroll
        for (int i = 0; i < GB; ++i) if (b0 + i < nblk) { const int kb = kb_lo + 32 * (b0 + i);
            f32x16 s;
#pragma unroll
            for (int r = 0; r < 16; ++r) s[r] = 0.f;
#pragma unroll
            for (int ks = 0; ks < 4; ++ks) s = mfma32(kf[i][ks], qf[ks], s);
            if (MASKED) {
#pragma unroll
                for (int r = 0; r < 16; ++r) { const int rel = qpos - (kb + crow32(r, hh)); if (rel < 0 || rel >= 128) s[r] = -1e30f; } }
            float bm = s[0];
#pragma unroll
            for (int r = 1; r < 16; ++r) bm = fmaxf(bm, s[r]);
            bm = max_x32(bm);
            const float mn = fmaxf(m, bm), alpha = __builtin_amdgcn_exp2f(m - mn); m = mn;
            float ps = 0.f;
#pragma unroll
            for (int r = 0; r < 16; ++r) { s[r] = __builtin_amdgcn_exp2f(s[r] - mn); ps += s[r]; }
            l = l * alpha + ps;
#pragma unroll
            for (int r = 0; r < 16; ++r) { o0[r] *= alpha; o1[r] *= alpha; }
#pragma unroll
            for (int s2 = 0; s2 < 2; ++s2) {
                v4u pw; pw.x = cvt_pk_bf16(s[8 * s2], s[8 * s2 + 1]); pw.y = cvt_pk_bf16(s[8 * s2 + 2], s[8 * s2 + 3]); pw.z = cvt_pk_bf16(s[8 * s2 + 4], s[8 * s2 + 5]); pw.w = cvt_pk_bf16(s[8 * s2 + 6], s[8 * s2 + 7]);
                const bf16x8 pb = __builtin_bit_cast(bf16x8, pw);
                { v4u aw; aw.x = vf[i][s2][0][0].x; aw.y = vf[i][s2][0][0].y; aw.z = vf[i][s2][0][1].x; aw.w = vf[i][s2][0][1].y; o0 = mfma32(__builtin_bit_cast(bf16x8, aw), pb, o0); }
                { v4u aw; aw.x = vf[i][s2][1][0].x; aw.y = vf[i][s2][1][0].y; aw.z = vf[i][s2][1][1].x; aw.w = vf[i][s2][1][1].y; o1 = mfma32(__builtin_bit_cast(bf16x8, aw), pb, o1); } }
        }
    }
    lsum = add_x32(l);
}
__device__ __forceinline__ void flash_store(bf16* dst  , int rstride, const f32x16& o0, const f32x16& o1, float lsum, int lane) {
    const int r32 = lane & 31, hh = lane >> 5; const float inv = 1.0f / lsum; bf16* p = dst + (size_t)r32 * rstride + 4 * hh;
#pragma unroll
    for (int k = 0; k < 4; ++k) { *(GAS v2u*)(p + 8 * k) = pack4((f32x4){o0[4 * k] * inv, o0[4 * k + 1] * inv, o0[4 * k + 2] * inv, o0[4 * k + 3] * inv});
        *(GAS v2u*)(p + 32 + 8 * k) = pack4((f32x4){o1[4 * k] * inv, o1[4 * k + 1] * inv, o1[4 * k + 2] * inv, o1[4 * k + 3] * inv}); }
}
__device__ __forceinline__ void memattn_prompt_task(Frame& F, int layer, int task) {
    int lane_ = F.lane; asm volatile("" : "+v"(lane_)); const int lane = lane_, r32 = lane & 31, hh = lane >> 5; const int hm = task & 3, qt = task >> 2;
    const int row = qt * 32 + r32, b = (qt * 32) >> 13;
    bf16x8 qf[4];
    if (layer == 0) { const bf16* qp = (const bf16*)(F.ws + WS_PROJ) + (size_t)row * NCOLA + RWKV_COLS + hm * 64; const float* gn = F.in[I_MQN];
        float x[4][8]; float ss = 0.f;
#pragma unroll
        for (int ks = 0; ks < 4; ++ks) { const v4u w = *(const GAS v4u*)(qp + 16 * ks + 8 * hh); const unsigned ww[4] = {w.x, w.y, w.z, w.w};
#pragma unroll
            for (int i = 0; i < 4; ++i) { x[ks][2 * i] = bflo(ww[i]); x[ks][2 * i + 1] = bfhi(ww[i]); ss += x[ks][2 * i] * x[ks][2 * i] + x[ks][2 * i + 1] * x[ks][2 * i + 1]; } }
        ss = add_x32(ss); const float rs = rsqrtf(ss * (1.0f / 64.0f) + 1e-6f) * C2Q;
#pragma unroll
        for (int ks = 0; ks < 4; ++ks) {
#pragma unroll
            for (int i = 0; i < 8; ++i) x[ks][i] *= rs * gn[16 * ks + 8 * hh + i];
            qf[ks] = pack_frag(x[ks]); }
    } else { const bf16* qp = (const bf16*)(F.ws + WS_Q1) + (size_t)row * DM + 768 + hm * 64;
#pragma unroll
        for (int ks = 0; ks < 4; ++ks) qf[ks] = *(const GAS bf16x8*)(qp + 16 * ks + 8 * hh); }
    const bf16* Kp = (const bf16*)(F.ws + WS_MK) + (size_t)((layer * 2 + b) * 4 + hm) * 256 * 64;
    const bf16* VTp = (const bf16*)(F.ws + WS_MVT) + (size_t)((layer * 2 + b) * 4 + hm) * 64 * 256;
    f32x16 o0, o1; float ls;
    flash32<false, 4>(qf, Kp, 64, VTp, 256, 0, 8, 0, -1e30f, 0.f, o0, o1, ls, lane);
    flash_store((bf16*)(F.ws + WS_MIX) + (size_t)(qt * 32) * DM + 768 + hm * 64, DM, o0, o1, ls, lane);
}
__device__ __forceinline__ void swa_prompt_task(Frame& F, int task) {
    int lane_ = F.lane; asm volatile("" : "+v"(lane_)); const int lane = lane_, r32 = lane & 31, hh = lane >> 5; const int hq = task % NH, qt = task / NH;
    const int b = qt >> 8, tq = (qt & 255) * 32, row = qt * 32 + r32, kvh = hq / 3;
    const bf16* qp = (const bf16*)(F.ws + WS_Q1) + (size_t)row * DM + hq * 64;
    bf16x8 qf[4];
#pragma unroll
    for (int ks = 0; ks < 4; ++ks) qf[ks] = *(const GAS bf16x8*)(qp + 16 * ks + 8 * hh);
    const bf16* Kp = (const bf16*)(F.ws + WS_K1) + (size_t)(b * T) * 256 + kvh * 64;
    const bf16* VTp = (const bf16*)(F.ws + WS_VT1) + (size_t)(b * 4 + kvh) * 64 * T;
    const int kb_lo = tq >= 128 ? tq - 128 : 0, nblk = (tq - kb_lo) / 32 + 1;
    const float sink = F.in[I_SINKS][hq] * LOG2E;
    f32x16 o0, o1; float ls;
    flash32<true, 3>(qf, Kp, 256, VTp, T, kb_lo, nblk, tq + r32, sink, 1.0f, o0, o1, ls, lane);
    flash_store((bf16*)(F.ws + WS_MIX) + (size_t)(qt * 32) * DM + hq * 64, DM, o0, o1, ls, lane);
}
template <int NQ, bool WINDOW>
__device__ __forceinline__ void small_attn(const LAS float* ql, LAS float* sc, int NKP, const float* k1, const float* v1, int kst1, int nk1, const bf16* k2, const bf16* v2, int kst2, int nk2,
                                           const float* sinkg  , bf16* out0, int ostride_q, int lane) {
    const int sub = lane >> 4, dq = lane & 15, nk = nk1 + nk2;
    f32x4 qv[NQ];
#pragma unroll
    for (int qi = 0; qi < NQ; ++qi) qv[qi] = *(const LAS f32x4*)(ql + qi * 64 + 4 * dq);
    constexpr int KBAT = NQ > 4 ? 4 : 8;
    for (int kg0 = 0; kg0 < nk1; kg0 += 4 * KBAT) { f32x4 kv[KBAT];
#pragma unroll
        for (int u = 0; u < KBAT; ++u) kv[u] = *(const GAS f32x4*)(k1 + (size_t)(kg0 + 4 * u + sub) * kst1 + 4 * dq);
#pragma unroll
        for (int u = 0; u < KBAT; ++u) { const int key = kg0 + 4 * u + sub;
#pragma unroll
            for (int qi = 0; qi < NQ; ++qi) { const f32x4 p = qv[qi] * kv[u]; const float s = sum16((p[0] + p[1]) + (p[2] + p[3])); if (dq == 0) sc[qi * NKP + key] = s; } } }
    for (int kg = nk1; kg < nk; kg += 4) { const int key = kg + sub; const f32x4 kv = unpack4(*(const GAS v2u*)(k2 + (size_t)(key - nk1) * kst2 + 4 * dq));
#pragma unroll
        for (int qi = 0; qi < NQ; ++qi) { const f32x4 p = qv[qi] * kv; const float s = sum16((p[0] + p[1]) + (p[2] + p[3])); if (dq == 0) sc[qi * NKP + key] = s; } }
    LDS_WAIT(); asm volatile("" ::: "memory");
#pragma unroll
    for (int qi = 0; qi < NQ; ++qi) { float sv[5]; const float sk_ = sinkg ? sinkg[qi >> 2] * LOG2E : -1e30f; float mx = sk_;
#pragma unroll
        for (int t = 0; t < 5; ++t) { const int key = lane + 64 * t; float s = -1e30f; if (key < nk) { s = sc[qi * NKP + key]; if (WINDOW) { const int i = qi & 3; if (key < i + 1 || key > 128 + i) s = -1e30f; } } sv[t] = s; mx = fmaxf(mx, s); }
        mx = wave_max(mx); float sum = 0.f;
#pragma unroll
        for (int t = 0; t < 5; ++t) { sv[t] = __builtin_amdgcn_exp2f(sv[t] - mx); sum += sv[t]; }
        sum = wave_sum(sum) + (sinkg ? __builtin_amdgcn_exp2f(sk_ - mx) : 0.f); const float inv = 1.0f / sum;
#pragma unroll
        for (int t = 0; t < 5; ++t) { const int key = lane + 64 * t; if (key < nk) sc[qi * NKP + key] = sv[t] * inv; } }
    LDS_WAIT(); asm volatile("" ::: "memory");
    f32x4 acc[NQ];
#pragma unroll
    for (int qi = 0; qi < NQ; ++qi) acc[qi] = (f32x4){0.f, 0.f, 0.f, 0.f};
    for (int kg0 = 0; kg0 < nk1; kg0 += 4 * KBAT) { f32x4 vv[KBAT];
#pragma unroll
        for (int u = 0; u < KBAT; ++u) vv[u] = *(const GAS f32x4*)(v1 + (size_t)(kg0 + 4 * u + sub) * kst1 + 4 * dq);
#pragma unroll
        for (int u = 0; u < KBAT; ++u) { const int key = kg0 + 4 * u + sub;
#pragma unroll
            for (int qi = 0; qi < NQ; ++qi) acc[qi] += vv[u] * sc[qi * NKP + key]; } }
    for (int kg = nk1; kg < nk; kg += 4) { const int key = kg + sub; const f32x4 vv = unpack4(*(const GAS v2u*)(v2 + (size_t)(key - nk1) * kst2 + 4 * dq));
#pragma unroll
        for (int qi = 0; qi < NQ; ++qi) acc[qi] += vv * sc[qi * NKP + key]; }
#pragma unroll
    for (int qi = 0; qi < NQ; ++qi) { f32x4 a = acc[qi];
#pragma unroll
        for (int e = 0; e < 4; ++e) { a[e] = add_x16(a[e]); a[e] = add_x32(a[e]); }
        if (sub == 0) *(GAS v2u*)(out0 + (size_t)(qi & 3) * ostride_q + (qi >> 2) * 64 + 4 * dq) = pack4(a); }
    LDS_WAIT(); asm volatile("" ::: "memory");
}
__device__ __forceinline__ void memattn_sample_task(Frame& F, int layer, int task, LAS float* wl  ) {
    int lane_ = F.lane; asm volatile("" : "+v"(lane_)); const int lane = lane_, b = task >> 2, hm = task & 3; LAS float* ql = wl; LAS float* sc = wl + 12 * 64;
#pragma unroll
    for (int i = 0; i < 4; ++i) { const int row = RP + b * ST + i; float x;
        if (layer == 0) { x = bf2f(((const bf16*)(F.ws + WS_PROJ))[(size_t)row * NCOLA + RWKV_COLS + hm * 64 + lane]); const float ss = wave_sum(x * x); x *= rsqrtf(ss * (1.0f / 64.0f) + 1e-6f) * C2Q * F.in[I_MQN][lane]; }
        else x = bf2f(((const bf16*)(F.ws + WS_Q1))[(size_t)row * DM + 768 + hm * 64 + lane]);
        ql[i * 64 + lane] = x; }
    LDS_WAIT(); asm volatile("" ::: "memory");
    const float* k1 = F.in[I_CMK] + (((size_t)layer * SB + b) * NMEM * 4 + hm) * 64; const float* v1 = F.in[I_CMV] + (((size_t)layer * SB + b) * NMEM * 4 + hm) * 64;
    small_attn<4, false>(ql, sc, 264, k1, v1, 256, 256, nullptr, nullptr, 0, 0, nullptr, (bf16*)(F.ws + WS_MIX) + (size_t)(RP + b * ST) * DM + 768 + hm * 64, DM, lane);
}
__device__ __forceinline__ void swa_sample_task(Frame& F, int task, LAS float* wl) {
    int lane_ = F.lane; asm volatile("" : "+v"(lane_)); const int lane = lane_, b = task >> 2, kvh = task & 3; LAS float* ql = wl; LAS float* sc = wl + 12 * 64;
#pragma unroll
    for (int qi = 0; qi < 12; ++qi) { const int i = qi & 3, gq = qi >> 2, hq = kvh * 3 + gq; const int row = RP + b * ST + i;
        ql[qi * 64 + lane] = bf2f(((const bf16*)(F.ws + WS_Q1))[(size_t)row * DM + hq * 64 + lane]); }
    LDS_WAIT(); asm volatile("" ::: "memory");
    const float* k1 = F.in[I_CSK] + ((size_t)b * 128 * 4 + kvh) * 64; const float* v1 = F.in[I_CSV] + ((size_t)b * 128 * 4 + kvh) * 64;
    const bf16* k2 = (const bf16*)(F.ws + WS_K1) + (size_t)(RP + b * ST) * 256 + kvh * 64; const bf16* v2 = (const bf16*)(F.ws + WS_V1) + (size_t)(RP + b * ST) * 256 + kvh * 64;
    small_attn<12, true>(ql, sc, 136, k1, v1, 256, 128, k2, v2, 256, 4, F.in[I_SINKS] + kvh * 3, (bf16*)(F.ws + WS_MIX) + (size_t)(RP + b * ST) * DM + kvh * 3 * 64, DM, lane);
}

constexpr int N_PHASES = 13;
template <int PM> __global__ void __launch_bounds__(NWAVES * 64, 2) yoco_fwd(Args args) {
    extern __shared__ __attribute__((aligned(16))) unsigned char lds[];
    Frame F;
    F.lds = (LAS unsigned char*)lds; F.lds_g = lds;
    F.wave = __builtin_amdgcn_readfirstlane((int)threadIdx.x >> 6); F.lane = mk_lane(); F.tid = F.wave * 64 + F.lane;
    F.G = gridDim.x; { const int bx = blockIdx.x; F.vcu = (F.G % 8 == 0) ? (bx % 8) * (F.G / 8) + bx / 8 : bx; }
    F.in = args.in; F.out = args.out; F.ws = args.ws; F.ctl = (gu32*)(args.ws + WS_CTL);
    for (int u = F.tid; u < (LDS_BYTES - LDSCTL_OFF) / 4; u += NWAVES * 64) ((LAS unsigned*)(F.lds + LDSCTL_OFF))[u] = 0u;
    __syncthreads();
    const int lo = args.ph_lo, hi = args.ph_hi;
    XcdBarrier bar; bar.wave0 = F.wave == 0; bar.bar = (unsigned*)(F.ctl + CW_BAR); bar.x = 0; bar.st = nullptr;
    bar = xcd_barrier_post((unsigned*)(F.ctl + CW_BAR), (volatile LAS unsigned*)(F.lds + MISC_OFF) + 8, F.wave == 0);
#define IN(k) (((PM >> (k)) & 1) && lo <= (k) && (k) < hi)
#ifndef MK_DUP
#define MK_DUP -1
#endif
#define PH_REP(k) ((MK_DUP == (k)) ? 2 : 1)
#define SEAM(k) do { if (IN(k) && IN((k) + 1)) xcd_barrier(bar); } while (0)
    const int gw = F.vcu * NWAVES + F.wave, NGW = F.G * NWAVES;
#define SSQ ((float*)(F.ws + WS_SSQ))
#define HB ((bf16*)(F.ws + WS_HB))
#define MIX ((bf16*)(F.ws + WS_MIX))
#define HH ((bf16*)(F.ws + WS_H))
#define PHASE_BEGIN() do { int z_ = 0; unsigned char* ws_ = args.ws; float* out_ = args.out; asm volatile("" : "+s"(z_), "+s"(ws_), "+s"(out_)); F.in = args.in + z_; F.ws = ws_; F.out = out_; \
                           F.lane = mk_lane(); F.tid = F.wave * 64 + F.lane; } while (0)

    if (IN(0)) for (int rep_ = 0; rep_ < PH_REP(0); ++rep_) { PHASE_BEGIN(); p0_prologue(F); } SEAM(0);

    if (IN(1)) for (int rep_ = 0; rep_ < PH_REP(1); ++rep_) { PHASE_BEGIN();
        { pg8::Gemm g{HB, (const bf16*)(F.ws + WS_WA), R, NCOLA, DM}; pg8::StaticOrder S; S.init(R, NCOLA, F.G, (int)blockIdx.x, DM);
          pg8::EpiScaleBf16<0> E{(bf16*)(F.ws + WS_PROJ), NCOLA, SSQ};
          pg8::gemm_phase<pg8::EpiScaleBf16<0>, pg8::StaticOrder, true, true>(F.lds + RING_OFF, g, S, E, F.wave, F.lane); }
#ifndef NO_MEMKV
        { pg8::Gemm g{(const bf16*)(F.ws + WS_MB), (const bf16*)(F.ws + WS_WM), 512, 1024, DM}; pg8::StaticOrder S; S.init(512, 1024, F.G, (int)blockIdx.x, DM);
          pg8::EpiMemKV E{F.ws, F.out, F.in[I_MKN]};
          pg8::gemm_phase<pg8::EpiMemKV, pg8::StaticOrder, true, true>(F.lds + RING_OFF, g, S, E, F.wave, F.lane); }
#endif
    } SEAM(1);

    if (IN(2)) for (int rep_ = 0; rep_ < ((MK_DUP == 2 || (MK_DUP >= 20 && MK_DUP < 30)) ? 2 : 1); ++rep_) { PHASE_BEGIN();
        const int half = F.wave >> 2; const int gw = F.vcu * NWAVES + F.wave, NGW = F.G * NWAVES;
        LAS unsigned char* hb = F.lds + half * PREP_HALF; LAS float* wtot = (LAS float*)(F.lds + WTOT_OFF + half * 1024);
        const int slim = (rep_ == 1 && MK_DUP == 21) ? 3 : (rep_ == 1 && MK_DUP == 22) ? 5 : 99;
        if (!(rep_ == 1 && MK_DUP == 20)) for (int pi = F.vcu; pi < NUNIT / 2; pi += F.G) rwkv_prep_unit(F, 2 * pi + half, hb, wtot, slim);
        if (!(rep_ == 1 && (MK_DUP == 21 || MK_DUP == 22))) for (int t = gw; t < SB * NH + 2; t += NGW) {
            if (t < SB * NH) rwkv_sample_task(F, t);
            else { const int b = t - SB * NH; const bf16* lr = (const bf16*)(F.ws + WS_PROJ) + (size_t)(b * T + T - 1) * NCOLA; float* o = F.out + O_PSHIFT + (size_t)b * RWKV_COLS;
                for (int q = F.lane; q < RWKV_COLS; q += 64) o[q] = bf2f(lr[q]); } }
    } SEAM(2);

    if (IN(3)) for (int rep_ = 0; rep_ < ((MK_DUP == 30 || MK_DUP == 31) ? 2 : 1); ++rep_) { PHASE_BEGIN();
        const int nscan = NB * NH * 4;
        if (F.vcu < nscan) { if (F.wave == 0 && (rep_ == 0 || MK_DUP == 31)) rwkv_scan_chain(F, F.vcu >> 2, F.vcu & 3); }
        else if (rep_ == 0 || MK_DUP == 30) { const int ow = (F.vcu - nscan) * NWAVES + F.wave, NOW = (F.G - nscan) * NWAVES; LAS float* wl = (LAS float*)(F.lds + F.wave * 12288);
            for (int t = ow; t < 2048 + 512; t += NOW) { if (t < 2048) memattn_prompt_task(F, 0, t); else memattn_sample_task(F, 0, t - 2048, wl); } }
    } SEAM(3);

    if (IN(4)) for (int rep_ = 0; rep_ < PH_REP(4); ++rep_) { PHASE_BEGIN(); for (int it = gw; it < NUNIT * 4; it += NGW) rwkv_yout_item(F, it); } SEAM(4);

    if (IN(5)) for (int rep_ = 0; rep_ < PH_REP(5); ++rep_) { PHASE_BEGIN(); pg8::Gemm g{MIX, (const bf16*)(F.ws + WS_WOUT), R, DM, DM}; pg8::TailOrder S; S.init(F.G, (int)blockIdx.x, DM, S_K1);
        pg8::EpiResid E{F.in[I_XP], F.in[I_XS], RP, F.out + O_Y, HB, SSQ, (float*)(F.ws + WS_SLAB), S_K1};
        pg8::gemm_phase<pg8::EpiResid, pg8::TailOrder, true, true>(F.lds + RING_OFF, g, S, E, F.wave, F.lane); } SEAM(5);
    if (IN(6)) for (int rep_ = 0; rep_ < PH_REP(6); ++rep_) { PHASE_BEGIN(); finalize_sample(F, F.in[I_XS], S_K1, true); xcd_barrier(bar);
        pg8::Gemm g{HB, (const bf16*)(F.ws + WS_WUP), R, FF, DM}; pg8::StaticOrder S; S.init(R, FF, F.G, (int)blockIdx.x, DM);
        pg8::EpiScaleBf16<1> E{HH, FF, SSQ};
        pg8::gemm_phase<pg8::EpiScaleBf16<1>, pg8::StaticOrder, true, true>(F.lds + RING_OFF, g, S, E, F.wave, F.lane); } SEAM(6);
    if (IN(7)) for (int rep_ = 0; rep_ < PH_REP(7); ++rep_) { PHASE_BEGIN(); pg8::Gemm g{HH, (const bf16*)(F.ws + WS_WDN), R, DM, FF}; pg8::TailOrder S; S.init(F.G, (int)blockIdx.x, FF, S_K4);
        pg8::EpiResid E{F.out + O_Y, F.out + O_Y + (size_t)RP * DM, RP, F.out + O_Y, HB, SSQ, (float*)(F.ws + WS_SLAB), S_K4};
        pg8::gemm_phase<pg8::EpiResid, pg8::TailOrder, true, true>(F.lds + RING_OFF, g, S, E, F.wave, F.lane); } SEAM(7);

    if (IN(8)) for (int rep_ = 0; rep_ < PH_REP(8); ++rep_) { PHASE_BEGIN(); finalize_sample(F, F.out + O_Y + (size_t)RP * DM, S_K4, true); xcd_barrier(bar);
        pg8::Gemm g{HB, (const bf16*)(F.ws + WS_WB), R, NCOLB, DM}; pg8::StaticOrder S; S.init(R, NCOLB, F.G, (int)blockIdx.x, DM);
        pg8::EpiL1 E{F.ws, F.out, F.in[I_QN], F.in[I_MQN] + 64, F.in[I_KN]};
        pg8::gemm_phase<pg8::EpiL1, pg8::StaticOrder, true, true>(F.lds + RING_OFF, g, S, E, F.wave, F.lane); } SEAM(8);

    if (IN(9)) for (int rep_ = 0; rep_ < PH_REP(9); ++rep_) { PHASE_BEGIN(); LAS float* wl = (LAS float*)(F.lds + F.wave * 12288);
        for (int t = gw; t < 6144 + 2048 + 512 + 512; t += NGW) {
            if (t < 6144) swa_prompt_task(F, t); else if (t < 8192) memattn_prompt_task(F, 1, t - 6144);
            else if (t < 8704) swa_sample_task(F, t - 8192, wl); else memattn_sample_task(F, 1, t - 8704, wl); }
    } SEAM(9);

    if (IN(10)) for (int rep_ = 0; rep_ < PH_REP(10); ++rep_) { PHASE_BEGIN(); pg8::Gemm g{MIX, (const bf16*)(F.ws + WS_WOUT) + (size_t)DM * DM, R, DM, DM}; pg8::TailOrder S; S.init(F.G, (int)blockIdx.x, DM, S_K1);
        pg8::EpiResid E{F.out + O_Y, F.out + O_Y + (size_t)RP * DM, RP, F.out + O_Y, HB, SSQ, (float*)(F.ws + WS_SLAB), S_K1};
        pg8::gemm_phase<pg8::EpiResid, pg8::TailOrder, true, true>(F.lds + RING_OFF, g, S, E, F.wave, F.lane); } SEAM(10);
    if (IN(11)) for (int rep_ = 0; rep_ < PH_REP(11); ++rep_) { PHASE_BEGIN(); finalize_sample(F, F.out + O_Y + (size_t)RP * DM, S_K1, true); xcd_barrier(bar);
        pg8::Gemm g{HB, (const bf16*)(F.ws + WS_WUP) + (size_t)DM * FF, R, FF, DM}; pg8::StaticOrder S; S.init(R, FF, F.G, (int)blockIdx.x, DM);
        pg8::EpiScaleBf16<1> E{HH, FF, SSQ};
        pg8::gemm_phase<pg8::EpiScaleBf16<1>, pg8::StaticOrder, true, true>(F.lds + RING_OFF, g, S, E, F.wave, F.lane); } SEAM(11);
    if (IN(12)) for (int rep_ = 0; rep_ < PH_REP(12); ++rep_) { PHASE_BEGIN(); pg8::Gemm g{HH, (const bf16*)(F.ws + WS_WDN) + (size_t)DM * FF, R, DM, FF}; pg8::TailOrder S; S.init(F.G, (int)blockIdx.x, FF, S_K4);
        pg8::EpiResid E{F.out + O_Y, F.out + O_Y + (size_t)RP * DM, RP, F.out + O_Y, nullptr, nullptr, (float*)(F.ws + WS_SLAB), S_K4};
        pg8::gemm_phase<pg8::EpiResid, pg8::TailOrder, true, true>(F.lds + RING_OFF, g, S, E, F.wave, F.lane);
        xcd_barrier(bar); finalize_sample(F, F.out + O_Y + (size_t)RP * DM, S_K4, false); }
#undef IN
#undef SEAM
#undef SSQ
#undef HB
#undef MIX
#undef HH
#undef PHASE_BEGIN
}

template <int PM> static void launch_pm(int grid, hipStream_t stream, const Args& a) { hipLaunchKernelGGL(yoco_fwd<PM>, dim3(grid), dim3(NWAVES * 64), LDS_BYTES, stream, a); }
template <int PM> static bool set_lds() { return hipFuncSetAttribute((const void*)yoco_fwd<PM>, hipFuncAttributeMaxDynamicSharedMemorySize, LDS_BYTES) == hipSuccess; }
extern "C" void kernel_launch(void* const* d_in, const int* in_sizes, int n_in, void* d_out, int out_size, void* d_ws, size_t ws_size, hipStream_t stream) {
    static int grid = 0;
    if (grid == 0) {
        if (n_in != N_IN || (size_t)out_size != O_END || ws_size < WS_END) { fprintf(stderr, "kernel_launch: unexpected shapes (n_in %d, out %d, ws %zu < %zu)\n", n_in, out_size, ws_size, (size_t)WS_END); grid = -1; return; }
        int dev = 0, cus = 0;
        if (hipGetDevice(&dev) != hipSuccess || hipDeviceGetAttribute(&cus, hipDeviceAttributeMultiprocessorCount, dev) != hipSuccess) { grid = -1; return; }
        bool ok = true;
#if MK_ONE_LAUNCH
        ok = set_lds<0x1fff>();
#else
        ok = set_lds<1>() && set_lds<2>() && set_lds<4>() && set_lds<8>() && set_lds<16>() && set_lds<32>() && set_lds<64>() && set_lds<128>() && set_lds<256>() && set_lds<512>() && set_lds<1024>() && set_lds<2048>() && set_lds<4096>();
#endif
        if (!ok) { grid = -1; return; }
        (void)hipGetLastError();
        grid = cus;
    }
    if (grid < 0) return;
    (void)hipMemsetAsync((char*)d_ws + WS_CTL, 0, CTL_ZERO_BYTES, stream);
    Args a{};
    for (int i = 0; i < N_IN; ++i) a.in[i] = (const float*)d_in[i];
    a.out = (float*)d_out; a.ws = (unsigned char*)d_ws;
#if MK_ONE_LAUNCH
    a.ph_lo = 0; a.ph_hi = N_PHASES; launch_pm<0x1fff>(grid, stream, a);
#else
#define LP(p) a.ph_lo = (p); a.ph_hi = (p) + 1; launch_pm<(1 << (p))>(grid, stream, a);
    LP(0) LP(1) LP(2) LP(3) LP(4) LP(5) LP(6) LP(7) LP(8) LP(9) LP(10) LP(11) LP(12)
#undef LP
#endif
}
```

Before: 1.647 ms.

## Prefetch RWKV prep inputs, parallelize inverse solve, use DPP reductions

The RWKV prep unit now loads the next unit's projection rows into registers while the current unit is computed, and stages them through LDS so previous-row shifts read from shared memory instead of global. The triangular inverse that ran on one wave is spread over all four waves, each handling a column slice with 4-lane DPP partial sums over a permuted N layout. Wave sum/max reductions switch from ds_swizzle to DPP moves, and __syncthreads is replaced by a barrier that waits only on LDS counters. A repeated phase-7 pass gets its output redirected to scratch with a row mask and skips the secondary writes. Register pressure rises from the prefetch buffers.

```diff
diff --git a/kernel.hip b/kernel.hip
--- a/kernel.hip
+++ b/kernel.hip
@@ -52,6 +52,10 @@
 __device__ __forceinline__ float add_x32(float v) { auto r = __builtin_amdgcn_permlane32_swap(__float_as_uint(v), __float_as_uint(v), false, false); return __uint_as_float(r[0]) + __uint_as_float(r[1]); }
 __device__ __forceinline__ float max_x32(float v) { auto r = __builtin_amdgcn_permlane32_swap(__float_as_uint(v), __float_as_uint(v), false, false); return fmaxf(__uint_as_float(r[0]), __uint_as_float(r[1])); }
 __device__ __forceinline__ float add_x16(float v) { return v + swz_xor<16>(v); }
+template <int CTRL> __device__ __forceinline__ float dpp_mov(float v) { return __int_as_float(__builtin_amdgcn_update_dpp(0, __float_as_int(v), CTRL, 0xf, 0xf, false)); }
+__device__ __forceinline__ float sum16_dpp(float v) { v += dpp_mov<0xB1>(v); v += dpp_mov<0x4E>(v); v += dpp_mov<0x141>(v); v += dpp_mov<0x140>(v); return v; }
+__device__ __forceinline__ float max16_dpp(float v) { v = fmaxf(v, dpp_mov<0xB1>(v)); v = fmaxf(v, dpp_mov<0x4E>(v)); v = fmaxf(v, dpp_mov<0x141>(v)); v = fmaxf(v, dpp_mov<0x140>(v)); return v; }
+__device__ __forceinline__ float sum4_dpp(float v) { v += dpp_mov<0xB1>(v); v += dpp_mov<0x4E>(v); return v; }
 __device__ __forceinline__ float hsum4(f32x4 a) { return (a[0] + a[1]) + (a[2] + a[3]); }
 __device__ __forceinline__ float row_rstd(const float* ssq, int row) {
     const f32x4* p = (const f32x4*)(ssq + (size_t)row * 16);
@@ -79,7 +83,7 @@
 };
 struct EpiResid {
     static constexpr bool PERM = true, AFTER_DRAIN = false;
-    const float* base; const float* base2; int split; float* out; bf16_t* hb; float* ssq_out; float* slab; int S;
+    const float* base; const float* base2; int split; float* out; bf16_t* hb; float* ssq_out; float* slab; int S; int omask = -1;
     __device__ __forceinline__ void operator()(const f32x4 (&acc)[2][2][4][2], const Unit& u, int wr, int wc, int fr_, int fq_) const {
         int fr = fr_, fq = fq_; asm volatile("" : "+v"(fr), "+v"(fq));
         if (slab && u.pm >= 64) {
@@ -98,7 +102,7 @@
 #pragma unroll
             for (int m = 0; m < 4; ++m) { const int row = row0 + ai * HALF + m * 16;
                 const float* bp = (row < split ? base + (size_t)row * 1024 : base2 + (size_t)(row - split) * 1024) + col0;
-                float* op = out + (size_t)row * 1024 + col0; float ss = 0.f;
+                float* op = out + (size_t)(row & omask) * 1024 + col0; float ss = 0.f;
 #pragma unroll
                 for (int bj = 0; bj < 2; ++bj) { const f32x4 b0 = *(const f32x4*)(bp + bj * HALF), b1 = *(const f32x4*)(bp + bj * HALF + 4);
                     const f32x4 h0 = b0 + acc[ai][bj][m][0], h1 = b1 + acc[ai][bj][m][1];
@@ -304,10 +308,10 @@
 __device__ __forceinline__ f32x4 unpack4(v2u w) { return (f32x4){bflo(w.x), bfhi(w.x), bflo(w.y), bfhi(w.y)}; }
 __device__ __forceinline__ f32x4 mfma16(bf16x8 a, bf16x8 b, f32x4 c) { return __builtin_amdgcn_mfma_f32_16x16x32_bf16(a, b, c, 0, 0, 0); }
 __device__ __forceinline__ f32x16 mfma32(bf16x8 a, bf16x8 b, f32x16 c) { return __builtin_amdgcn_mfma_f32_32x32x16_bf16(a, b, c, 0, 0, 0); }
-using pg8::swz_xor; using pg8::add_x32; using pg8::max_x32; using pg8::add_x16;
-__device__ __forceinline__ float sum16(float v) { v += swz_xor<1>(v); v += swz_xor<2>(v); v += swz_xor<4>(v); v += swz_xor<8>(v); return v; }
-__device__ __forceinline__ float wave_sum(float v) { v = sum16(v); v = add_x16(v); return add_x32(v); }
-__device__ __forceinline__ float wave_max(float v) { v = fmaxf(v, swz_xor<1>(v)); v = fmaxf(v, swz_xor<2>(v)); v = fmaxf(v, swz_xor<4>(v)); v = fmaxf(v, swz_xor<8>(v)); v = fmaxf(v, swz_xor<16>(v)); return max_x32(v); }
+using pg8::swz_xor; using pg8::add_x32; using pg8::max_x32; using pg8::add_x16; using pg8::sum16_dpp; using pg8::max16_dpp; using pg8::sum4_dpp;
+__device__ __forceinline__ float sum16(float v) { return sum16_dpp(v); }
+__device__ __forceinline__ float wave_sum(float v) { v = sum16_dpp(v); v = add_x16(v); return add_x32(v); }
+__device__ __forceinline__ float wave_max(float v) { v = max16_dpp(v); v = fmaxf(v, swz_xor<16>(v)); return max_x32(v); }
 __device__ __forceinline__ float fsigmoid(float x) { return 1.0f / (1.0f + __expf(-x)); }
 __device__ __forceinline__ float ftanh(float x) { const float e = __expf(2.0f * x); return 1.0f - 2.0f / (e + 1.0f); }
 namespace pg8 {
@@ -610,52 +614,86 @@
     v4u w; w.x = cvt_pk_bf16(v[0], v[1]); w.y = cvt_pk_bf16(v[2], v[3]); w.z = cvt_pk_bf16(v[4], v[5]); w.w = cvt_pk_bf16(v[6], v[7]); return __builtin_bit_cast(bf16x8, w);
 }
 
-__device__ __forceinline__ void rwkv_prep_unit(Frame& F, int unit, LAS unsigned char* hb, LAS float* wtot, int stage_limit = 99) {
+struct PrepPf { v4u raw[3][2]; v4u prv; v4u lc[2][2], lp[2][2]; };
+__device__ __forceinline__ void prep_issue(Frame& F, int unit, PrepPf& pf) {
+    const int th = (F.wave & 3) * 64 + F.lane; const int chunk = unit / NH, h = unit % NH, row0 = chunk * 64; const bool first = (chunk & 127) == 0;
+    const bf16* proj = (const bf16*)(F.ws + WS_PROJ);
+#pragma unroll
+    for (int a = 0; a < 3; ++a)
+#pragma unroll
+        for (int i = 0; i < 2; ++i) { const int id = th + 256 * i; pf.raw[a][i] = *(const GAS v4u*)(proj + (size_t)(row0 + (id >> 3)) * NCOLA + a * 768 + h * 64 + (id & 7) * 8); }
+    pf.prv = (v4u){0u, 0u, 0u, 0u};
+    if (th < 24 && !first) pf.prv = *(const GAS v4u*)(proj + (size_t)(row0 - 1) * NCOLA + (th >> 3) * 768 + h * 64 + (th & 7) * 8);
+    { const int w = F.wave & 3, g = F.lane >> 4, c = F.lane & 15, t = 16 * w + c; const bf16* cr = proj + (size_t)(row0 + t) * NCOLA; const bool hp = !(first && t == 0);
+#pragma unroll
+      for (int a = 0; a < 2; ++a)
+#pragma unroll
+          for (int ks = 0; ks < 2; ++ks) { const int col = 2304 + 64 * a + 32 * ks + 8 * g; pf.lc[a][ks] = *(const GAS v4u*)(cr + col); pf.lp[a][ks] = (v4u){0u, 0u, 0u, 0u}; if (hp) pf.lp[a][ks] = *(const GAS v4u*)(cr - NCOLA + col); } }
+}
+__device__ __forceinline__ void shift8(v4u cw, v4u pw, const float* mu, float (&o)[8]) {
+    const f32x4 m0 = *(const GAS f32x4*)mu, m1 = *(const GAS f32x4*)(mu + 4);
+    const float cf[8] = {bflo(cw.x), bfhi(cw.x), bflo(cw.y), bfhi(cw.y), bflo(cw.z), bfhi(cw.z), bflo(cw.w), bfhi(cw.w)};
+    const float pf_[8] = {bflo(pw.x), bfhi(pw.x), bflo(pw.y), bfhi(pw.y), bflo(pw.z), bfhi(pw.z), bflo(pw.w), bfhi(pw.w)};
+    const float mf[8] = {m0[0], m0[1], m0[2], m0[3], m1[0], m1[1], m1[2], m1[3]};
+#pragma unroll
+    for (int i = 0; i < 8; ++i) o[i] = cf[i] + (pf_[i] - cf[i]) * mf[i];
+}
+#define HBAR() do { asm volatile("s_waitcnt lgkmcnt(0)" ::: "memory"); __builtin_amdgcn_s_barrier(); asm volatile("" ::: "memory"); } while (0)
+__device__ __forceinline__ void rwkv_prep_unit(Frame& F, int unit, LAS unsigned char* hb, LAS float* wtot, LAS unsigned char* prow, PrepPf& pf, bool has_next, int next_unit, int stage_limit = 99) {
     int w_ = F.wave & 3, lane_ = F.lane; asm volatile("" : "+s"(w_), "+v"(lane_));
     const int w = w_, lane = lane_, g = lane >> 4, c = lane & 15;
     const int chunk = unit / NH, h = unit % NH, row0 = chunk * 64; const bool first = (chunk & 127) == 0;
     const bf16* proj = (const bf16*)(F.ws + WS_PROJ);
     unsigned char* rec = F.ws + WS_REC + (size_t)rec_index(chunk, h) * REC_BYTES;
     LAS unsigned char* const s0 = hb, * const s1 = hb + SLOT, * const s2 = hb + 2 * SLOT, * const s3 = hb + 3 * SLOT, * const s4 = hb + 4 * SLOT, * const s5 = hb + 5 * SLOT, * const s6 = hb + 6 * SLOT, * const s7 = hb + 7 * SLOT;
+    float mur[4], muk[4], muv[4], w0[4], a0[4], kkc[4], kac[4], rkc[4];
+#pragma unroll
+    for (int n = 0; n < 4; ++n) { const int col = h * 64 + 16 * n + c; mur[n] = F.in[I_MU][col]; muk[n] = F.in[I_MU][768 + col]; muv[n] = F.in[I_MU][1536 + col];
+        w0[n] = F.in[I_W0][col]; a0[n] = F.in[I_A0][col]; kkc[n] = F.in[I_KK][col]; kac[n] = F.in[I_KA][col]; rkc[n] = F.in[I_RK][col]; }
     f32x4 dw[4], da[4]; zero4(dw); zero4(da);
+    { const int th = w * 64 + lane;
+#pragma unroll
+      for (int a = 0; a < 3; ++a)
+#pragma unroll
+          for (int i = 0; i < 2; ++i) { const int id = th + 256 * i; *(LAS v4u*)(hb + a * SLOT + (id >> 3) * LSTR + (id & 7) * 16) = pf.raw[a][i]; }
+      if (th < 24) *(LAS v4u*)(prow + (th >> 3) * 128 + (th & 7) * 16) = pf.prv; }
     {
-        const int t = 16 * w + c; const bf16* cr = proj + (size_t)(row0 + t) * NCOLA; const bf16* pr = (first && t == 0) ? nullptr : cr - NCOLA;
         const bf16* Ww2 = (const bf16*)(F.ws + WS_WW2); const bf16* Wa2 = (const bf16*)(F.ws + WS_WA2);
 #pragma unroll
         for (int ks = 0; ks < 2; ++ks) { const int l0 = 32 * ks + 8 * g; float x[8];
-            load_shift8(cr + 2304 + l0, pr ? pr + 2304 + l0 : nullptr, F.in[I_MU] + 2304 + l0, x);
+            shift8(pf.lc[0][ks], pf.lp[0][ks], F.in[I_MU] + 2304 + l0, x);
 #pragma unroll
             for (int i = 0; i < 8; ++i) x[i] = ftanh(x[i]);
             const bf16x8 aw = pack_frag(x);
-            load_shift8(cr + 2368 + l0, pr ? pr + 2368 + l0 : nullptr, F.in[I_MU] + 2368 + l0, x);
+            shift8(pf.lc[1][ks], pf.lp[1][ks], F.in[I_MU] + 2368 + l0, x);
             const bf16x8 aa = pack_frag(x);
 #pragma unroll
             for (int n = 0; n < 4; ++n) { const size_t wo = (size_t)(h * 64 + 16 * n + c) * 64 + l0;
                 dw[n] = mfma16(aw, *(const GAS bf16x8*)(Ww2 + wo), dw[n]); da[n] = mfma16(aa, *(const GAS bf16x8*)(Wa2 + wo), da[n]); } }
     }
+    HBAR();
+    if (has_next) prep_issue(F, next_unit, pf);
     f32x4 rt[4], kh[4], lw[4], at_[4], bt_[4], kt_[4], bh_[4], vv[4]; float gam[4]; float bon[4] = {0.f, 0.f, 0.f, 0.f}; float ssk[4] = {0.f, 0.f, 0.f, 0.f};
     f32x4 kkr[4], aa_[4], kp[4], rr[4];
     {
-        float mur[4], muk[4], muv[4], w0[4], a0[4], kkc[4], kac[4], rkc[4];
-#pragma unroll
-        for (int n = 0; n < 4; ++n) { const int col = h * 64 + 16 * n + c; mur[n] = F.in[I_MU][col]; muk[n] = F.in[I_MU][768 + col]; muv[n] = F.in[I_MU][1536 + col];
-            w0[n] = F.in[I_W0][col]; a0[n] = F.in[I_A0][col]; kkc[n] = F.in[I_KK][col]; kac[n] = F.in[I_KA][col]; rkc[n] = F.in[I_RK][col]; }
-#pragma unroll
-        for (int reg = 0; reg < 4; ++reg) { const int t = 16 * w + 4 * g + reg; const bool hp = !(first && t == 0);
-            const GAS bf16* cr = (const GAS bf16*)(proj + (size_t)(row0 + t) * NCOLA + h * 64 + c); const GAS bf16* pr = hp ? cr - NCOLA : cr;
+
+        const LAS unsigned char* pbase = (w == 0 && g == 0) ? prow + c * 2 : hb + (16 * w + 4 * g - 1) * LSTR + c * 2; const int pstr = (w == 0 && g == 0) ? 128 : SLOT;
+        float rp[4], kpv[4], vp[4];
+#pragma unroll
+        for (int n = 0; n < 4; ++n) { rp[n] = bf2f(*(const LAS bf16*)(pbase + 32 * n)); kpv[n] = bf2f(*(const LAS bf16*)(pbase + pstr + 32 * n)); vp[n] = bf2f(*(const LAS bf16*)(pbase + 2 * pstr + 32 * n)); }
+#pragma unroll
+        for (int reg = 0; reg < 4; ++reg) { const int t = 16 * w + 4 * g + reg; const LAS unsigned char* cr = hb + t * LSTR + c * 2;
 #pragma unroll
             for (int n = 0; n < 4; ++n) {
-                const float r0 = bf2f(cr[16 * n]), k0 = bf2f(cr[16 * n + 768]), v0 = bf2f(cr[16 * n + 1536]);
-                float r1 = bf2f(pr[16 * n]), k1 = bf2f(pr[16 * n + 768]), v1 = bf2f(pr[16 * n + 1536]);
-                if (!hp) { r1 = 0.f; k1 = 0.f; v1 = 0.f; }
+                const float r0 = bf2f(*(const LAS bf16*)(cr + 32 * n)), k0 = bf2f(*(const LAS bf16*)(cr + SLOT + 32 * n)), v0 = bf2f(*(const LAS bf16*)(cr + 2 * SLOT + 32 * n));
+                const float r1 = rp[n], k1 = kpv[n], v1 = vp[n]; rp[n] = r0; kpv[n] = k0; vp[n] = v0;
                 const float r = r0 + (r1 - r0) * mur[n], k = k0 + (k1 - k0) * muk[n], v = v0 + (v1 - v0) * muv[n];
                 const float y = -(w0[n] + dw[n][reg]);
                 const float sp = fmaxf(y, 0.f) + __logf(1.0f + __expf(-fabsf(y)));
                 lw[n][reg] = -__expf(-sp - 0.5f);
                 const float a = fsigmoid(a0[n] + da[n][reg]);
                 aa_[n][reg] = a; kkr[n][reg] = k * kkc[n]; kp[n][reg] = k * (1.0f + (a - 1.0f) * kac[n]); rr[n][reg] = r; vv[n][reg] = v;
-                ssk[reg] += kkr[n][reg] * kkr[n][reg]; bon[reg] += r * kp[n][reg] * rkc[n]; }
-            asm volatile("" ::: "memory"); }
+                ssk[reg] += kkr[n][reg] * kkr[n][reg]; bon[reg] += r * kp[n][reg] * rkc[n]; } }
     }
 #pragma unroll
     for (int reg = 0; reg < 4; ++reg) { ssk[reg] = sum16(ssk[reg]); bon[reg] = sum16(bon[reg]); ssk[reg] = 1.0f / fmaxf(sqrtf(ssk[reg]), 1e-12f); }
@@ -665,7 +703,7 @@
         const float tot = inc[3]; const float t1 = __shfl(tot, (lane - 16) & 63), t2 = __shfl(tot, (lane - 32) & 63), t3 = __shfl(tot, (lane - 48) & 63);
         const float pre = (g >= 1 ? t1 : 0.f) + (g >= 2 ? t2 : 0.f) + (g >= 3 ? t3 : 0.f);
         Lc[n] = inc + pre; if (g == 3) wtot[w * 64 + 16 * n + c] = pre + tot; }
-    __syncthreads();
+    HBAR();
 #pragma unroll
     for (int n = 0; n < 4; ++n) { const int j = 16 * n + c; const float t0 = wtot[j], t1 = wtot[64 + j], t2 = wtot[128 + j], t3 = wtot[192 + j];
         const float base = (w >= 1 ? t0 : 0.f) + (w >= 2 ? t1 : 0.f) + (w >= 3 ? t2 : 0.f); const float LC = (t0 + t1) + (t2 + t3);
@@ -682,7 +720,7 @@
 #pragma unroll
         for (int reg = 0; reg < 4; ++reg) bv[reg] = bon[reg] * vv[n][reg];
         *(GAS v2u*)(rec + REC_BV + ((w * 64 + lane) * 4 + n) * 8) = pack4(bv); }
-    __syncthreads();
+    HBAR();
     if (stage_limit <= 3) return;
     f32x4 aN[4], aMk[4], aMbr[4], aMkr[4]; zero4(aN); zero4(aMk); zero4(aMbr); zero4(aMkr);
     mm_strip2(aN, aMk, s0, s1, s2, w, c, g);
@@ -692,32 +730,37 @@
 #pragma unroll
         for (int reg = 0; reg < 4; ++reg) { const int row = 16 * w + 4 * g + reg, col = 16 * n + c;
             if (!(col < row)) { aN[n][reg] = 0.f; aMk[n][reg] = 0.f; } if (!(row <= col)) { aMbr[n][reg] = 0.f; aMkr[n][reg] = 0.f; } }
-    __syncthreads();
+    HBAR();
     LAS float* Nf = (LAS float*)s0;
 #pragma unroll
     for (int n = 0; n < 4; ++n)
 #pragma unroll
-        for (int reg = 0; reg < 4; ++reg) Nf[(16 * w + 4 * g + reg) * 64 + 16 * n + c] = aN[n][reg];
+        for (int reg = 0; reg < 4; ++reg) Nf[(16 * w + 4 * g + reg) * 64 + (c & 3) * 16 + 4 * n + (c >> 2)] = aN[n][reg];
     st_T(s2, aMk, w, c, g);
     st_T(s3, aMbr, w, c, g);
-    __syncthreads();
-    if (w == 0) {
-        float col[64];
-#pragma unroll
-        for (int t = 0; t < 64; ++t) col[t] = 0.f;
-#pragma unroll
-        for (int t = 0; t < 64; ++t) { float pv[4] = {(t == lane) ? 1.0f : 0.0f, 0.f, 0.f, 0.f};
-#pragma unroll
-            for (int u4 = 0; u4 < (t + 3) / 4; ++u4) { const f32x4 nv = *(const LAS f32x4*)(Nf + t * 64 + 4 * u4);
-#pragma unroll
-                for (int e = 0; e < 4; ++e) if (4 * u4 + e < t) pv[e] = fmaf(nv[e], col[4 * u4 + e], pv[e]); }
-            const float val = (pv[0] + pv[1]) + (pv[2] + pv[3]);
-            col[t] = val; *(LAS bf16*)(s7 + t * LSTR + lane * 2) = f2bf(val); }
-    }
-    __syncthreads();
+    HBAR();
+    {
+        const int q = lane & 3, sl = lane >> 2; float cq[16];
+#pragma unroll
+        for (int k = 0; k < 16; ++k) cq[k] = 0.f;
+        for (int t = 0; t < 16 * w; ++t) if (q == 0) *(LAS bf16*)(s7 + t * LSTR + (16 * w + sl) * 2) = (bf16)0;
+#pragma unroll
+        for (int t = 0; t < 64; ++t) if (t >= 16 * w) {
+            float part = 0.f;
+#pragma unroll
+            for (int k4 = 0; k4 < (t + 15) / 16; ++k4) { const f32x4 nv = *(const LAS f32x4*)(Nf + t * 64 + q * 16 + 4 * k4);
+#pragma unroll
+                for (int e = 0; e < 4; ++e) if (4 * (4 * k4 + e) < t) part = fmaf(nv[e], cq[4 * k4 + e], part); }
+            part = sum4_dpp(part);
+            const float val = part + ((t == 16 * w + sl) ? 1.0f : 0.0f);
+            cq[t >> 2] = (q == (t & 3)) ? val : cq[t >> 2];
+            if (q == 0) *(LAS bf16*)(s7 + t * LSTR + (16 * w + sl) * 2) = f2bf(val);
+        }
+    }
+    HBAR();
     if (stage_limit <= 5) return;
     { f32x4 aW[4], aNk[4]; zero4(aW); zero4(aNk); mm_strip2(aW, aNk, s7, s4, s2, w, c, g); st_T(s0, aW, w, c, g); st_T(s1, aNk, w, c, g); }
-    __syncthreads();
+    HBAR();
     { f32x4 aP[4]; zero4(aP); mm_strip(aP, s0, s5, w, c, g);
 #pragma unroll
       for (int n = 0; n < 4; ++n)
@@ -735,7 +778,7 @@
           for (int reg = 0; reg < 4; ++reg) *(GAS bf16*)(rec + REC_RY + ((w * 2 + (n >> 1)) * 64 + 16 * (2 * (n & 1) + (c >> 3)) + 4 * g + reg) * 16 + 2 * (c & 7)) = f2bf(aRy[n][reg] + rt[n][reg]);
       st_T(s4, aZq, w, c, g);
       st_T(s7, aZy, w, c, g); }
-    __syncthreads();
+    HBAR();
     { f32x4 aQ[4], aY[4]; zero4(aQ); zero4(aY); mm_strip(aQ, s4, s6, w, c, g); mm_strip(aY, s7, s6, w, c, g);
 #pragma unroll
       for (int n = 0; n < 4; ++n) { *(GAS v2u*)(rec + REC_QS + ((n * 64 + lane) * 4 + w) * 8) = pack4(aQ[n]);
@@ -1082,7 +1125,8 @@
         const int half = F.wave >> 2; const int gw = F.vcu * NWAVES + F.wave, NGW = F.G * NWAVES;
         LAS unsigned char* hb = F.lds + half * PREP_HALF; LAS float* wtot = (LAS float*)(F.lds + WTOT_OFF + half * 1024);
         const int slim = (rep_ == 1 && MK_DUP == 21) ? 3 : (rep_ == 1 && MK_DUP == 22) ? 5 : 99;
-        if (!(rep_ == 1 && MK_DUP == 20)) for (int pi = F.vcu; pi < NUNIT / 2; pi += F.G) rwkv_prep_unit(F, 2 * pi + half, hb, wtot, slim);
+        if (!(rep_ == 1 && MK_DUP == 20)) { LAS unsigned char* prow = F.lds + WTOT_OFF + 2048 + half * 512; PrepPf pf; if (F.vcu < NUNIT / 2) prep_issue(F, 2 * F.vcu + half, pf);
+            for (int pi = F.vcu; pi < NUNIT / 2; pi += F.G) rwkv_prep_unit(F, 2 * pi + half, hb, wtot, prow, pf, pi + F.G < NUNIT / 2, 2 * (pi + F.G) + half, slim); }
         if (!(rep_ == 1 && (MK_DUP == 21 || MK_DUP == 22))) for (int t = gw; t < SB * NH + 2; t += NGW) {
             if (t < SB * NH) rwkv_sample_task(F, t);
             else { const int b = t - SB * NH; const bf16* lr = (const bf16*)(F.ws + WS_PROJ) + (size_t)(b * T + T - 1) * NCOLA; float* o = F.out + O_PSHIFT + (size_t)b * RWKV_COLS;
@@ -1106,7 +1150,7 @@
         pg8::EpiScaleBf16<1> E{HH, FF, SSQ};
         pg8::gemm_phase<pg8::EpiScaleBf16<1>, pg8::StaticOrder, true, true>(F.lds + RING_OFF, g, S, E, F.wave, F.lane); } SEAM(6);
     if (IN(7)) for (int rep_ = 0; rep_ < PH_REP(7); ++rep_) { PHASE_BEGIN(); pg8::Gemm g{HH, (const bf16*)(F.ws + WS_WDN), R, DM, FF}; pg8::TailOrder S; S.init(F.G, (int)blockIdx.x, FF, S_K4);
-        pg8::EpiResid E{F.out + O_Y, F.out + O_Y + (size_t)RP * DM, RP, F.out + O_Y, HB, SSQ, (float*)(F.ws + WS_SLAB), S_K4};
+        pg8::EpiResid E{F.out + O_Y, F.out + O_Y + (size_t)RP * DM, RP, rep_ == 0 ? F.out + O_Y : (float*)(F.ws + WS_PROJ), rep_ == 0 ? HB : nullptr, rep_ == 0 ? SSQ : nullptr, (float*)(F.ws + WS_SLAB), S_K4, rep_ == 0 ? -1 : 255};
         pg8::gemm_phase<pg8::EpiResid, pg8::TailOrder, true, true>(F.lds + RING_OFF, g, S, E, F.wave, F.lane); } SEAM(7);
 
     if (IN(8)) for (int rep_ = 0; rep_ < PH_REP(8); ++rep_) { PHASE_BEGIN(); finalize_sample(F, F.out + O_Y + (size_t)RP * DM, S_K4, true); xcd_barrier(bar);
```

After: 1.562 ms. 1.05x faster.
